# Optimization experiments

Hardware: AMD Instinct MI355X
Metric: run time of the kernel (lower is better)

Reference implementation:

```python
"""Hybrid autoregressive decoder block (DEPTH layers, here 1).

Per layer (pre-RMSNorm, plain residual adds):
  1. token mixing: RMSNorm -> ONE combined input projection whose columns are partitioned
     into two parallel head groups reading the same normalised input:
       group A (512 wide, 4 heads): mLSTM matrix memory, chunkwise-parallel with an
         exponential input gate, sigmoid forget gate and running-max stabiliser;
       group B (512 wide, 4 heads): gated linear attention (GLA) with a low-rank
         per-key-channel decay gate, chunked;
     outputs concatenated over head groups -> ONE output projection -> residual add.
  2. memory cross-attention: RMSNorm(x) queries, RMSNorm(mem) keys/values, 4 heads.
  3. squared-ReLU MLP (hidden 4*D_MODEL).
Final RMSNorm.

Inputs: x (BATCH, SEQ, D_MODEL) f32, mem (BATCH, MEM_LEN, D_MODEL) f32, per-layer
parameters stacked over a leading DEPTH axis, final norm gain (D_MODEL,).
Output: (BATCH, SEQ, D_MODEL).
"""
import jax, jax.numpy as jnp
from jax import lax
import numpy as np

D_MODEL = 1024
BATCH = 16
SEQ = 4096
DEPTH = 1

MEM_LEN = 256
CHUNK = 64
EPS = 1e-6
MLSTM_HEADS = 4
MLSTM_W = D_MODEL // 2
MLSTM_HD = MLSTM_W // MLSTM_HEADS
CONV_W = 4
F_BIAS_LO = 3.0
F_BIAS_HI = 6.0
GLA_HEADS = 4
GLA_WV = D_MODEL // 2
GLA_WK = GLA_WV // 2
GLA_DK = GLA_WK // GLA_HEADS
GLA_RANK = 16
GLA_TAU = 16.0
XATTN_HEADS = 4
XATTN_HD = D_MODEL // XATTN_HEADS
D_FF = 4 * D_MODEL

IN_SPLITS = [MLSTM_W, MLSTM_W, MLSTM_W, MLSTM_W, MLSTM_HEADS, MLSTM_HEADS,
             GLA_WK, GLA_WK, GLA_WV, GLA_WV, GLA_RANK]
D_IN = sum(IN_SPLITS)
IN_SPLIT_IDX = [int(c) for c in np.cumsum(IN_SPLITS)[:-1]]
MIX_W = MLSTM_W + GLA_WV


def rmsnorm(x, g):
    xf = x.astype(jnp.float32)
    y = xf * lax.rsqrt(jnp.mean(xf * xf, axis=-1, keepdims=True) + EPS)
    return y.astype(x.dtype) * g


def head_rmsnorm(h, g):
    y = h * lax.rsqrt(jnp.mean(h * h, axis=-1, keepdims=True) + EPS)
    B, S = y.shape[:2]
    return y.reshape(B, S, -1) * g.astype(jnp.float32)


def causal_conv(x, w, b):
    S = x.shape[1]
    xp = jnp.pad(x, ((0, 0), (CONV_W - 1, 0), (0, 0)))
    y = xp[:, 0:S] * w[0]
    for j in range(1, CONV_W):
        y = y + xp[:, j:j + S] * w[j]
    return y + b


def to_chunks(t, n_heads):
    B, S = t.shape[:2]
    return t.reshape(B, S // CHUNK, CHUNK, n_heads, -1).transpose(1, 0, 3, 2, 4)


def gate_chunks(t):
    B, S, H = t.shape
    return t.reshape(B, S // CHUNK, CHUNK, H).transpose(1, 0, 3, 2)


def from_chunks(t):
    NC, B, H, L, d = t.shape
    return t.transpose(1, 0, 3, 2, 4).reshape(B, NC * L, H, d)


def mlstm_chunkwise(q, k, v, log_i, log_f):
    """mLSTM: C_t = f_t C_{t-1} + i_t k_t v_t^T, n_t = f_t n_{t-1} + i_t k_t,
    h_t = (q_t C_t) / max(|q_t . n_t|, 1); stored stabilised as C = exp(m) C'.
    q,k,v: (NC, B, H, L, d) f32; log_i, log_f: (NC, B, H, L) f32."""
    NC, B, H, L, d = q.shape
    causal = jnp.tril(jnp.ones((L, L), dtype=bool))

    def step(carry, inp):
        C, n, m = carry
        qc, kc, vc, li, lf = inp
        b = jnp.cumsum(lf, axis=-1)
        D = jnp.where(causal, b[..., :, None] - b[..., None, :] + li[..., None, :], -jnp.inf)
        inter = b + m[..., None]
        m_t = jnp.maximum(jnp.max(D, axis=-1), inter)
        s = jnp.einsum('bhtd,bhsd->bhts', qc, kc) * jnp.exp(D - m_t[..., None])
        w_inter = jnp.exp(inter - m_t)
        num = (jnp.einsum('bhts,bhse->bhte', s, vc)
               + w_inter[..., None] * jnp.einsum('bhtd,bhde->bhte', qc, C))
        den = jnp.sum(s, axis=-1) + w_inter * jnp.einsum('bhtd,bhd->bht', qc, n)
        h = num / jnp.maximum(jnp.abs(den), jnp.exp(-m_t))[..., None]
        bL = b[..., -1]
        g = bL[..., None] - b + li
        m_new = jnp.maximum(bL + m, jnp.max(g, axis=-1))
        decay = jnp.exp(bL + m - m_new)
        wk = jnp.exp(g - m_new[..., None])[..., None] * kc
        C_new = decay[..., None, None] * C + jnp.einsum('bhsd,bhse->bhde', wk, vc)
        n_new = decay[..., None] * n + jnp.sum(wk, axis=2)
        return (C_new, n_new, m_new), h

    init = (jnp.zeros((B, H, d, v.shape[-1]), jnp.float32),
            jnp.zeros((B, H, d), jnp.float32),
            jnp.zeros((B, H), jnp.float32))
    _, h = lax.scan(step, init, (q, k, v, log_i, log_f))
    return h


def gla_chunkwise(q, k, v, log_a):
    """GLA: S_t = diag(a_t) S_{t-1} + k_t v_t^T, o_t = q_t S_t.
    q,k,log_a: (NC, B, H, L, dk) f32; v: (NC, B, H, L, dv) f32."""
    NC, B, H, L, dk = q.shape
    causal = jnp.tril(jnp.ones((L, L), dtype=bool))

    def step(Sst, inp):
        qc, kc, vc, la = inp
        b = jnp.cumsum(la, axis=2)
        diff = jnp.where(causal[:, :, None], b[:, :, :, None, :] - b[:, :, None, :, :], -jnp.inf)
        A = jnp.einsum('bhtd,bhsd,bhtsd->bhts', qc, kc, jnp.exp(diff))
        o = (jnp.einsum('bhts,bhse->bhte', A, vc)
             + jnp.einsum('bhtd,bhde->bhte', qc * jnp.exp(b), Sst))
        bL = b[:, :, -1]
        kw = kc * jnp.exp(bL[:, :, None] - b)
        S_new = jnp.exp(bL)[..., None] * Sst + jnp.einsum('bhsd,bhse->bhde', kw, vc)
        return S_new, o

    init = jnp.zeros((B, H, dk, v.shape[-1]), jnp.float32)
    _, o = lax.scan(step, init, (q, k, v, log_a))
    return o


def setup_inputs(seed: int = 0) -> dict:
    key = jax.random.key(seed)
    ks = jax.random.split(key, 24)
    f32 = jnp.float32

    def nrm(k, shape, scale):
        return jax.random.normal(k, shape, f32) * scale

    def gain(k, shape):
        return 1.0 + 0.01 * jax.random.normal(k, shape, f32)

    f_bias = (jnp.linspace(F_BIAS_LO, F_BIAS_HI, MLSTM_HEADS, dtype=f32)[None]
              + nrm(ks[6], (DEPTH, MLSTM_HEADS), 0.01))
    return {
        'x': nrm(ks[0], (BATCH, SEQ, D_MODEL), 1.0),
        'mem': nrm(ks[1], (BATCH, MEM_LEN, D_MODEL), 1.0),
        'mix_norm_g': gain(ks[2], (DEPTH, D_MODEL)),
        'w_in': nrm(ks[3], (DEPTH, D_MODEL, D_IN), D_MODEL ** -0.5),
        'conv_w': nrm(ks[4], (DEPTH, CONV_W, 2 * MLSTM_W), CONV_W ** -0.5),
        'conv_b': nrm(ks[5], (DEPTH, 2 * MLSTM_W), 0.01),
        'mlstm_i_b': nrm(ks[7], (DEPTH, MLSTM_HEADS), 0.1),
        'mlstm_f_b': f_bias,
        'mlstm_norm_g': gain(ks[8], (DEPTH, MLSTM_W)),
        'gla_wa2': nrm(ks[9], (DEPTH, GLA_RANK, GLA_WK), GLA_RANK ** -0.5),
        'gla_ba': nrm(ks[10], (DEPTH, GLA_WK), 0.1),
        'gla_norm_g': gain(ks[11], (DEPTH, GLA_WV)),
        'w_out': nrm(ks[12], (DEPTH, MIX_W, D_MODEL), MIX_W ** -0.5),
        'xattn_norm_g': gain(ks[13], (DEPTH, D_MODEL)),
        'mem_norm_g': gain(ks[14], (DEPTH, D_MODEL)),
        'wq_x': nrm(ks[15], (DEPTH, D_MODEL, D_MODEL), D_MODEL ** -0.5),
        'wk_x': nrm(ks[16], (DEPTH, D_MODEL, D_MODEL), D_MODEL ** -0.5),
        'wv_x': nrm(ks[17], (DEPTH, D_MODEL, D_MODEL), D_MODEL ** -0.5),
        'wo_x': nrm(ks[18], (DEPTH, D_MODEL, D_MODEL), D_MODEL ** -0.5),
        'mlp_norm_g': gain(ks[19], (DEPTH, D_MODEL)),
        'w1': nrm(ks[20], (DEPTH, D_MODEL, D_FF), D_MODEL ** -0.5),
        'w2': nrm(ks[21], (DEPTH, D_FF, D_MODEL), D_FF ** -0.5),
        'final_norm_g': gain(ks[22], (D_MODEL,)),
    }


def reference(x, mem, mix_norm_g, w_in, conv_w, conv_b, mlstm_i_b, mlstm_f_b, mlstm_norm_g,
              gla_wa2, gla_ba, gla_norm_g, w_out, xattn_norm_g, mem_norm_g, wq_x, wk_x, wv_x,
              wo_x, mlp_norm_g, w1, w2, final_norm_g):
    f32 = jnp.float32
    dt = x.dtype
    B, S, _ = x.shape
    M = mem.shape[1]
    for l in range(DEPTH):
        h = rmsnorm(x, mix_norm_g[l])
        u = h @ w_in[l]
        mq, mk, mv, mo, mi, mf, gq, gk, gv, gr, ga = jnp.split(u, IN_SPLIT_IDX, axis=-1)

        qk = jax.nn.silu(causal_conv(jnp.concatenate([mq, mk], axis=-1), conv_w[l], conv_b[l]))
        mq, mk = jnp.split(qk, 2, axis=-1)
        log_i = (mi + mlstm_i_b[l]).astype(f32)
        log_f = jax.nn.log_sigmoid((mf + mlstm_f_b[l]).astype(f32))
        h_m = mlstm_chunkwise(to_chunks((mq * MLSTM_HD ** -0.5).astype(f32), MLSTM_HEADS),
                              to_chunks(mk.astype(f32), MLSTM_HEADS),
                              to_chunks(mv.astype(f32), MLSTM_HEADS),
                              gate_chunks(log_i), gate_chunks(log_f))
        h_m = head_rmsnorm(from_chunks(h_m), mlstm_norm_g[l]).astype(dt) * jax.nn.sigmoid(mo)

        log_a = jax.nn.log_sigmoid((ga @ gla_wa2[l] + gla_ba[l]).astype(f32)) / GLA_TAU
        h_g = gla_chunkwise(to_chunks((gq * GLA_DK ** -0.5).astype(f32), GLA_HEADS),
                            to_chunks(gk.astype(f32), GLA_HEADS),
                            to_chunks(gv.astype(f32), GLA_HEADS),
                            to_chunks(log_a, GLA_HEADS))
        h_g = head_rmsnorm(from_chunks(h_g), gla_norm_g[l]).astype(dt) * jax.nn.silu(gr)

        x = x + jnp.concatenate([h_m, h_g], axis=-1) @ w_out[l]

        hq = (rmsnorm(x, xattn_norm_g[l]) @ wq_x[l]).reshape(B, S, XATTN_HEADS, XATTN_HD)
        mn = rmsnorm(mem, mem_norm_g[l])
        mk_ = (mn @ wk_x[l]).reshape(B, M, XATTN_HEADS, XATTN_HD)
        mv_ = (mn @ wv_x[l]).reshape(B, M, XATTN_HEADS, XATTN_HD)
        scores = jnp.einsum('bshd,bmhd->bhsm', hq, mk_).astype(f32) * (XATTN_HD ** -0.5)
        p = jax.nn.softmax(scores, axis=-1).astype(dt)
        att = jnp.einsum('bhsm,bmhd->bshd', p, mv_).reshape(B, S, D_MODEL)
        x = x + att @ wo_x[l]

        hm = rmsnorm(x, mlp_norm_g[l]) @ w1[l]
        x = x + jnp.square(jax.nn.relu(hm)) @ w2[l]
    return rmsnorm(x, final_norm_g)
```

## Files before the change

### kernel.hip

```cpp
#include <hip/hip_runtime.h>
#include <cstdio>
#include <cstdint>
namespace pg8 {
#define PG8_LAS __attribute__((address_space(3)))
typedef unsigned short bf16_t;
typedef short bf16x8 __attribute__((ext_vector_type(8)));
typedef float f32x4 __attribute__((ext_vector_type(4)));
typedef unsigned u32x4 __attribute__((ext_vector_type(4)));
constexpr int BM = 256, BK = 64, HALF = 128, HTB = HALF * BK * 2  , STAGE_BYTES = 8 * HTB, NXCD = 8, WGM = 8;

__host__ __device__ __forceinline__ int lds_byte(int r, int c) { const int st = (r >> 4) * 2 + (c >> 5), rr = r & 15, cc = c & 31, ob = rr * 64 + cc * 2; return st * 1024 + (ob ^ (((ob >> 9) & 1) << 5)); }
__host__ __device__ __forceinline__ void stage_rc(int b, int& R, int& C) { const int st = b / 1024, sb = b % 1024, swz = sb ^ (((sb >> 9) & 1) << 5); R = (st >> 1) * 16 + swz / 64; C = (st & 1) * 32 + (swz % 64) / 2; }
__host__ __device__ __forceinline__ int perm32(int rho) { const int n = rho >> 4, i = rho & 15; return 8 * (i >> 2) + 4 * n + (i & 3); }


struct Unit { int pm, pn; };
struct Gemm { const bf16_t* A; const bf16_t* Bt; int lda, ldb, K; };

struct StaticOrder {
    int nM, nN, nwg, G, c;
    __host__ __device__ void init(int M, int N, int G_, int c_) { nM = M / BM; nN = N / BM; nwg = nM * nN; G = G_; c = c_; }
    __host__ __device__ bool next(int i, Unit& u) const {
        const long L = (long)i * G + c; if (L >= nwg) return false;
        int wgid = (int)L; { const int q = nwg / NXCD, r = nwg % NXCD, xcd = wgid % NXCD, off = wgid / NXCD; wgid = (xcd < r ? xcd * (q + 1) : r * (q + 1) + (xcd - r) * q) + off; }
        const int nig = WGM * nN, gid = wgid / nig, fm = gid * WGM, gsz = (nM - fm) < WGM ? (nM - fm) : WGM;
        u.pm = fm + ((wgid % nig) % gsz); u.pn = (wgid % nig) / gsz; return true;
    }
    __device__ __forceinline__ const char* aptr(const Gemm& g, const Unit& u) const { return (const char*)g.A + (size_t)u.pm * BM * g.lda * 2; }
    __device__ __forceinline__ const char* bptr(const Gemm& g, const Unit& u) const { return (const char*)g.Bt + (size_t)u.pn * BM * g.ldb * 2; }
    __device__ __forceinline__ void a_ready(const Unit&) const {}
    __device__ __forceinline__ void done(const Unit&) const {}
};
template <int MODE> struct AttnOrder {
    int G, c;
    __device__ bool next(int i, Unit& u) const { const long L = (long)i * G + c; if (L >= 1024) return false; u.pm = (int)(L >> 2); u.pn = (int)(L & 3); return true; }
    __device__ __forceinline__ const char* aptr(const Gemm& g, const Unit& u) const { return (const char*)g.A + ((size_t)u.pm * 256 * 1024 + (size_t)u.pn * 256) * 2; }
    __device__ __forceinline__ const char* bptr(const Gemm& g, const Unit& u) const {
        return MODE == 0 ? (const char*)g.Bt + ((size_t)(u.pm >> 4) * 256 * 1024 + (size_t)u.pn * 256) * 2
                         : (const char*)g.Bt + ((size_t)u.pn * 256 * 4096 + (size_t)(u.pm >> 4) * 256) * 2; }
    __device__ __forceinline__ void a_ready(const Unit&) const {}
    __device__ __forceinline__ void done(const Unit&) const {}
};

__device__ __forceinline__ unsigned cvt_pk_bf16(float lo, float hi) { unsigned r; asm volatile("v_cvt_pk_bf16_f32 %0, %1, %2" : "=v"(r) : "v"(lo), "v"(hi)); return r; }
__device__ __forceinline__ float bf_lo(unsigned w) { return __uint_as_float(w << 16); }
__device__ __forceinline__ float bf_hi(unsigned w) { return __uint_as_float(w & 0xffff0000u); }

template <int RS  , int ACT, int RES, int OUTF32, int SSQ, int GATE>
struct Epi {
    static constexpr bool PERM = true, AFTER_DRAIN = false;
    void* out; int ldc; const float* rs; float scale; const void* base; float* ssp; float* gates;
    __device__ __forceinline__ void operator()(const f32x4 (&acc)[2][2][4][2], const Unit& u, int wr, int wc, int fr, int fq) const {
        const int row0 = u.pm * BM + wr * 64 + fr, col0 = u.pn * BM + wc * 32 + 8 * fq;
        const bool gate_tile = GATE && (u.pn == 14);
#pragma unroll
        for (int ai = 0; ai < 2; ++ai)
#pragma unroll
            for (int m = 0; m < 4; ++m) {
                const int r = row0 + ai * HALF + m * 16;
                float rsv = scale;
                if (RS == 1) rsv *= rs[r];
                if (RS == 2) { const f32x4* p = (const f32x4*)(rs + (size_t)r * 16); const f32x4 a = p[0], b = p[1], c = p[2], d = p[3];
                    const float s = ((a[0] + a[1]) + (a[2] + a[3])) + ((b[0] + b[1]) + (b[2] + b[3])) + ((c[0] + c[1]) + (c[2] + c[3])) + ((d[0] + d[1]) + (d[2] + d[3]));
                    rsv *= 1.0f / sqrtf(s * (1.0f / 1024.0f) + 1e-6f); }
                float ss = 0.f;
#pragma unroll
                for (int bj = 0; bj < 2; ++bj) {
                    f32x4 v0 = acc[ai][bj][m][0] * rsv, v1 = acc[ai][bj][m][1] * rsv;
                    if (ACT == 1) { v0 = __builtin_elementwise_max(v0, (f32x4){0.f, 0.f, 0.f, 0.f}); v1 = __builtin_elementwise_max(v1, (f32x4){0.f, 0.f, 0.f, 0.f}); v0 = v0 * v0; v1 = v1 * v1; }
                    const size_t off = (size_t)r * ldc + col0 + bj * HALF;
                    if (RES == 1) { const f32x4* bp = (const f32x4*)((const float*)base + off); v0 = v0 + bp[0]; v1 = v1 + bp[1]; }
                    if (RES == 2) { const u32x4 w = *(const u32x4*)((const bf16_t*)base + off);
                        v0 = v0 + (f32x4){bf_lo(w.x), bf_hi(w.x), bf_lo(w.y), bf_hi(w.y)}; v1 = v1 + (f32x4){bf_lo(w.z), bf_hi(w.z), bf_lo(w.w), bf_hi(w.w)}; }
                    if (SSQ) ss += ((v0[0] * v0[0] + v0[1] * v0[1]) + (v0[2] * v0[2] + v0[3] * v0[3])) + ((v1[0] * v1[0] + v1[1] * v1[1]) + (v1[2] * v1[2] + v1[3] * v1[3]));
                    if (gate_tile) { if (bj == 0 && wc == 0 && fq < 3) { f32x4* gp = (f32x4*)(gates + (size_t)r * 32 + 8 * fq); gp[0] = v0; gp[1] = v1; } }
                    else if (OUTF32) { f32x4* op = (f32x4*)((float*)out + off); op[0] = v0; op[1] = v1; }
                    else { u32x4 w; w.x = cvt_pk_bf16(v0[0], v0[1]); w.y = cvt_pk_bf16(v0[2], v0[3]); w.z = cvt_pk_bf16(v1[0], v1[1]); w.w = cvt_pk_bf16(v1[2], v1[3]);
                        *(u32x4*)((bf16_t*)out + off) = w; }
                }
                if (SSQ) { ss += __shfl_xor(ss, 16); ss += __shfl_xor(ss, 32); if (fq == 0) ssp[(size_t)r * 16 + u.pn * 4 + wc] = ss; }
                if (RS == 2 || RES != 0) asm volatile("" ::: "memory");
            }
    }
};

template <class Epi, class Sched, bool ALIGN_EPI = false, bool SP2 = false>
__device__ __forceinline__ void gemm_phase(PG8_LAS unsigned char* lds, const Gemm g, const Sched& S, const Epi& E) {
    const int tid = threadIdx.x, wid = __builtin_amdgcn_readfirstlane(tid >> 6), lane = tid & 63, wr = wid >> 2, wc = wid & 3, fr = lane & 15, fq = lane >> 4;
    const int K = g.K, nt = K / BK;
    unsigned voffA[2], voffB[2];
#pragma unroll
    for (int i = 0; i < 2; ++i) { int R, C; stage_rc(tid * 16 + i * 8192, R, C); const int Rb = Epi::PERM ? ((R & ~31) + perm32(R & 31)) : R;
        voffA[i] = (unsigned)(R * g.lda + C) * 2u; voffB[i] = (unsigned)(Rb * g.ldb + C) * 2u; }
    const size_t kstep = (size_t)(BK * 2);
    const size_t hstepA = (size_t)HALF * g.lda * 2, hstepB = (size_t)HALF * g.ldb * 2;
    const unsigned ldsw = (unsigned)wid * 1024u;
    const int aoff = lds_byte(wr * 64 + fr, fq * 8), boff = lds_byte(wc * 32 + fr, fq * 8);
#define PG8_SA(b, h) (((b) * 2 + (h)) * HTB)
#define PG8_SB(b, h) ((4 + (b) * 2 + (h)) * HTB)
#define PG8_STAGE(bufoff, gbase, voff) do { _Pragma("unroll") for (int _i = 0; _i < 2; ++_i) \
        __builtin_amdgcn_global_load_lds((const unsigned*)((const char*)(gbase) + (voff)[_i]), (PG8_LAS unsigned*)(lds + (bufoff) + ldsw + _i * 8192), 16, 0, 0); } while (0)
#define PG8_LDA(dst, b, h) do { _Pragma("unroll") for (int m = 0; m < 4; ++m) _Pragma("unroll") for (int k = 0; k < 2; ++k) dst[m][k] = *(const PG8_LAS bf16x8*)(lds + PG8_SA(b, h) + aoff + m * 2048 + k * 1024); } while (0)
#define PG8_LDB(dst, b, h) do { _Pragma("unroll") for (int n = 0; n < 2; ++n) _Pragma("unroll") for (int k = 0; k < 2; ++k) dst[n][k] = *(const PG8_LAS bf16x8*)(lds + PG8_SB(b, h) + boff + n * 2048 + k * 1024); } while (0)
#define PG8_MMA(ai, bj, At, Bt) do { __builtin_amdgcn_s_setprio(1); _Pragma("unroll") for (int m = 0; m < 4; ++m) _Pragma("unroll") for (int n = 0; n < 2; ++n) _Pragma("unroll") for (int k = 0; k < 2; ++k) \
        acc[ai][bj][m][n] = __builtin_amdgcn_mfma_f32_16x16x32_bf16(Bt[n][k], At[m][k], acc[ai][bj][m][n], 0, 0, 0); __builtin_amdgcn_s_setprio(0); } while (0)
#define PG8_WAIT_V(n) asm volatile("s_waitcnt vmcnt(" #n ")" ::: "memory")
#define PG8_WAIT_L(n) asm volatile("s_waitcnt lgkmcnt(" #n ")" ::: "memory")
#define PG8_BAR __builtin_amdgcn_s_barrier()
#define PG8_SCHED __builtin_amdgcn_sched_barrier(0)
    Unit cur, nxt; int ui = 0;
    if (!S.next(0, cur)) return;
    f32x4 acc[2][2][4][2];
#pragma unroll
    for (int a = 0; a < 2; ++a)
#pragma unroll
        for (int b = 0; b < 2; ++b)
#pragma unroll
            for (int m = 0; m < 4; ++m)
#pragma unroll
                for (int n = 0; n < 2; ++n) acc[a][b][m][n] = (f32x4){0.f, 0.f, 0.f, 0.f};
    bf16x8 At[4][2], B0[2][2], B1[2][2];
    const char* cA = S.aptr(g, cur); const char* cB = S.bptr(g, cur);
    S.a_ready(cur);
    if constexpr (SP2) {
        PG8_STAGE(PG8_SB(0, 0), cB, voffB); PG8_STAGE(PG8_SB(0, 1), cB + hstepB, voffB); PG8_STAGE(PG8_SA(0, 0), cA, voffA); PG8_STAGE(PG8_SA(0, 1), cA + hstepA, voffA);
        if (wr == 1) PG8_BAR;
        PG8_WAIT_V(2); PG8_BAR;
        PG8_STAGE(PG8_SB(1, 0), cB + kstep, voffB); PG8_STAGE(PG8_SA(1, 0), cA + kstep, voffA); PG8_STAGE(PG8_SB(1, 1), cB + hstepB + kstep, voffB);
        PG8_WAIT_V(6); PG8_BAR;
    } else {
        PG8_STAGE(PG8_SB(0, 0), cB, voffB); PG8_STAGE(PG8_SA(0, 0), cA, voffA); PG8_STAGE(PG8_SB(0, 1), cB + hstepB, voffB); PG8_STAGE(PG8_SA(0, 1), cA + hstepA, voffA);
        if (wr == 1) PG8_BAR;
        PG8_WAIT_V(4); PG8_BAR;
        PG8_STAGE(PG8_SB(1, 0), cB + kstep, voffB); PG8_STAGE(PG8_SA(1, 0), cA + kstep, voffA); PG8_STAGE(PG8_SB(1, 1), cB + hstepB + kstep, voffB);
        PG8_WAIT_V(6); PG8_BAR;
    }
    for (;;) {
        const bool has_next = S.next(ui + 1, nxt);
        const char* nA = has_next ? S.aptr(g, nxt) : cA; const char* nB = has_next ? S.bptr(g, nxt) : cB;
        _Pragma("unroll 1") for (int t = 0; t < nt; t += 2) {
            const bool last = (t == nt - 2);
            const char* a1 = cA + (size_t)(t + 1) * kstep;
            const char* a2 = last ? nA : cA + (size_t)(t + 2) * kstep; const char* b2 = last ? nB : cB + (size_t)(t + 2) * kstep;
            const char* a3 = a2 + kstep; const char* b3 = b2 + kstep;
            if (last && has_next) S.a_ready(nxt);
            if constexpr (SP2) {
            PG8_LDB(B0, 0, 0); PG8_LDB(B1, 0, 1); PG8_SCHED; PG8_LDA(At, 0, 0); PG8_STAGE(PG8_SA(1, 1), a1 + hstepA, voffA);
            PG8_WAIT_V(8); PG8_WAIT_L(0); PG8_BAR; PG8_MMA(0, 0, At, B0); PG8_MMA(0, 1, At, B1); PG8_BAR; PG8_SCHED;
            PG8_LDA(At, 0, 1); PG8_STAGE(PG8_SB(0, 0), b2, voffB); PG8_STAGE(PG8_SB(0, 1), b2 + hstepB, voffB); PG8_STAGE(PG8_SA(0, 0), a2, voffA);
            PG8_WAIT_V(8); PG8_WAIT_L(0); PG8_BAR; PG8_MMA(1, 0, At, B0); PG8_MMA(1, 1, At, B1); PG8_BAR; PG8_SCHED;
            PG8_LDB(B0, 1, 0); PG8_LDB(B1, 1, 1); PG8_SCHED; PG8_LDA(At, 1, 0); PG8_STAGE(PG8_SA(0, 1), a2 + hstepA, voffA);
            PG8_WAIT_V(8); PG8_WAIT_L(0); PG8_BAR; PG8_MMA(0, 0, At, B0); PG8_MMA(0, 1, At, B1); PG8_BAR; PG8_SCHED;
            PG8_LDA(At, 1, 1); PG8_STAGE(PG8_SB(1, 0), b3, voffB); PG8_STAGE(PG8_SB(1, 1), b3 + hstepB, voffB); PG8_STAGE(PG8_SA(1, 0), a3, voffA);
            PG8_WAIT_V(8); PG8_WAIT_L(0); PG8_BAR; PG8_MMA(1, 0, At, B0); PG8_MMA(1, 1, At, B1); PG8_BAR; PG8_SCHED;
            } else {
            PG8_LDB(B0, 0, 0); PG8_SCHED; PG8_LDA(At, 0, 0); PG8_STAGE(PG8_SA(1, 1), a1 + hstepA, voffA);
            PG8_WAIT_L(8); PG8_BAR; PG8_WAIT_L(0); PG8_MMA(0, 0, At, B0); PG8_BAR; PG8_SCHED;
            PG8_LDB(B1, 0, 1); PG8_STAGE(PG8_SB(0, 0), b2, voffB);
            PG8_BAR; PG8_WAIT_L(0); PG8_MMA(0, 1, At, B1); PG8_BAR;
            PG8_LDA(At, 0, 1); PG8_STAGE(PG8_SA(0, 0), a2, voffA);
            PG8_BAR; PG8_WAIT_L(0); PG8_MMA(1, 0, At, B0); PG8_BAR; PG8_SCHED;
            PG8_STAGE(PG8_SB(0, 1), b2 + hstepB, voffB);
            PG8_WAIT_V(6); PG8_BAR; PG8_MMA(1, 1, At, B1); PG8_BAR;
            PG8_LDB(B0, 1, 0); PG8_SCHED; PG8_LDA(At, 1, 0); PG8_STAGE(PG8_SA(0, 1), a2 + hstepA, voffA);
            PG8_WAIT_L(8); PG8_BAR; PG8_WAIT_L(0); PG8_MMA(0, 0, At, B0); PG8_BAR; PG8_SCHED;
            PG8_LDB(B1, 1, 1); PG8_STAGE(PG8_SB(1, 0), b3, voffB);
            PG8_BAR; PG8_WAIT_L(0); PG8_MMA(0, 1, At, B1); PG8_BAR;
            PG8_LDA(At, 1, 1); PG8_STAGE(PG8_SA(1, 0), a3, voffA);
            PG8_BAR; PG8_WAIT_L(0); PG8_MMA(1, 0, At, B0); PG8_BAR; PG8_SCHED;
            PG8_STAGE(PG8_SB(1, 1), b3 + hstepB, voffB);
            PG8_WAIT_V(6); PG8_BAR; PG8_MMA(1, 1, At, B1); PG8_BAR;
            }
        }
        if constexpr (ALIGN_EPI) { if (wr == 0) PG8_BAR; }
        if constexpr (!Epi::AFTER_DRAIN) { E(acc, cur, wr, wc, fr, fq); S.done(cur); }
        if (!has_next) break;
#pragma unroll
        for (int a = 0; a < 2; ++a)
#pragma unroll
            for (int b = 0; b < 2; ++b)
#pragma unroll
                for (int m = 0; m < 4; ++m)
#pragma unroll
                    for (int n = 0; n < 2; ++n) acc[a][b][m][n] = (f32x4){0.f, 0.f, 0.f, 0.f};
        cur = nxt; cA = nA; cB = nB; ++ui;
        if constexpr (ALIGN_EPI) { if (wr == 1) PG8_BAR; }
    }
    PG8_WAIT_V(0);
    if constexpr (!ALIGN_EPI) { if (wr == 0) PG8_BAR; }
    PG8_BAR;
    if constexpr (Epi::AFTER_DRAIN) { E.fused(acc, cur, wr, wc, fr, fq, lds, wid, lane); S.done(cur); }
#undef PG8_SA
#undef PG8_SB
#undef PG8_STAGE
#undef PG8_LDA
#undef PG8_LDB
#undef PG8_MMA
#undef PG8_WAIT_V
#undef PG8_WAIT_L
#undef PG8_BAR
#undef PG8_SCHED
}
}

constexpr int NWAVES = 8;
constexpr int BATCH = 16, SEQ = 4096, DM = 1024, T = BATCH * SEQ, MEML = 256, TMEM = BATCH * MEML, DFF = 4096, NU = 3584, NINP = 3840;
constexpr float EPS = 1e-6f;
constexpr size_t MiB = 1u << 20;
constexpr size_t WS_CTL = 0, CTL_ZERO_BYTES = 1 * MiB;
constexpr size_t WS_WIN = 2 * MiB, WS_WOUT = 10 * MiB, WS_WQ = 12 * MiB, WS_WK = 14 * MiB, WS_WV = 16 * MiB, WS_WO = 18 * MiB, WS_W1 = 20 * MiB, WS_W2 = 28 * MiB;
constexpr size_t WS_MEMN = 36 * MiB, WS_KB = 44 * MiB, WS_VT = 52 * MiB, WS_RSTD0 = 60 * MiB, WS_SSP1 = 61 * MiB, WS_SSP2 = 65 * MiB, WS_SSP3 = 69 * MiB;
constexpr size_t WS_GATES = 73 * MiB, WS_LI = 81 * MiB, WS_BF = 82 * MiB, WS_EBL = 83 * MiB;
constexpr size_t WS_XB = 96 * MiB, WS_X1 = 96 * MiB, WS_U = 224 * MiB, WS_QM = 672 * MiB, WS_KM = 736 * MiB, WS_QG = 800 * MiB, WS_KG = 832 * MiB, WS_KW = 864 * MiB;
constexpr size_t WS_HM = 896 * MiB, WS_X2 = 896 * MiB, WS_HQ = 224 * MiB, WS_P = 352 * MiB, WS_ATT = 480 * MiB, WS_HID = 224 * MiB, WS_END = 1024 * MiB;
constexpr size_t WS_NST = 84 * MiB, WS_KS = 86 * MiB, WS_MST = 88 * MiB, WS_BLM = 88 * MiB + 65536, WS_GMX = 88 * MiB + 131072, WS_CT = 96 * MiB;
constexpr size_t DO_KWM = 0, DO_ST = 64 * MiB;
constexpr int CW_BAR = 4096;
constexpr int LDS_BYTES = 163840, MISC_OFF = LDS_BYTES - 512;

#define LAS __attribute__((address_space(3)))
typedef unsigned short bf16;
typedef unsigned v4u __attribute__((ext_vector_type(4)));
typedef unsigned v2u __attribute__((ext_vector_type(2)));
typedef float f32x4 __attribute__((ext_vector_type(4)));
#define LDS_WAIT() asm volatile("s_waitcnt lgkmcnt(0)" ::: "memory")
__device__ __forceinline__ unsigned f2bf(float f) { unsigned u = __builtin_bit_cast(unsigned, f); return (u + 0x7fffu + ((u >> 16) & 1u)) >> 16; }
__device__ __forceinline__ unsigned pk2(float lo, float hi) { return f2bf(lo) | (f2bf(hi) << 16); }
__device__ __forceinline__ float bf2f(bf16 v) { return __uint_as_float((unsigned)v << 16); }
__device__ __forceinline__ float wave_sum(float v) {
#pragma unroll
    for (int o = 1; o < 64; o <<= 1) v += __shfl_xor(v, o);
    return v;
}
__device__ __forceinline__ float wave_max(float v) {
#pragma unroll
    for (int o = 1; o < 64; o <<= 1) v = fmaxf(v, __shfl_xor(v, o));
    return v;
}
__device__ __forceinline__ float logsig(float x) { return fminf(x, 0.f) - log1pf(expf(-fabsf(x))); }

#define XB_TMO      128
#define XB_XCNT(j)  (256  + 64 * (j))
#define XB_XSUB(j)  (1280 + 64 * (j))
#define XB_XGEN(j)  (2304 + 64 * (j))
#define XB_TOP      3328
#define XB_TOPGEN   3392
#define XCD_BAR_WORDS 3456
#define XB_SPIN_CAP (1u << 18)

__device__ __forceinline__ unsigned xb_ld(unsigned* p)              { return __hip_atomic_load(p, __ATOMIC_RELAXED, __HIP_MEMORY_SCOPE_AGENT); }
__device__ __forceinline__ unsigned xb_add(unsigned* p, unsigned v) { return __hip_atomic_fetch_add(p, v, __ATOMIC_RELAXED, __HIP_MEMORY_SCOPE_AGENT); }
__device__ __forceinline__ unsigned xb_xcc_id() { return (unsigned)__builtin_amdgcn_s_getreg((3 << 11) | 20) & 0xFu; }
#define XB_SPIN(cond, bar) do { unsigned _sp = 0; while (cond) { __builtin_amdgcn_s_sleep(1); \
    if ((++_sp & 255u) == 0u) { if (xb_ld(&(bar)[XB_TMO])) break; if (_sp > XB_SPIN_CAP) { atomicAdd(&(bar)[XB_TMO], 1u); break; } } } } while (0)

struct XcdBarrier {
    unsigned* bar; unsigned x;
    volatile LAS unsigned* st;
};

__device__ __forceinline__ XcdBarrier xcd_barrier_post(unsigned* bar, volatile LAS unsigned* st) {
    XcdBarrier b; b.bar = bar; b.x = xb_xcc_id(); b.st = st;
    if (threadIdx.x == 0) (void)xb_add(&bar[XB_XCNT(b.x)], 1u);
    return b;
}
__device__ __forceinline__ void xcd_barrier_complete(unsigned* bar, unsigned x, unsigned& nloc, unsigned& nx) {
    const unsigned G = gridDim.x * gridDim.y * gridDim.z;
    unsigned sum, cnt, mine, sp = 0u;
    for (;;) {
        sum = 0u; cnt = 0u; mine = 0u;
#pragma unroll
        for (unsigned j = 0; j < 16; ++j) { const unsigned c = xb_ld(&bar[XB_XCNT(j)]); sum += c; cnt += (c > 0u) ? 1u : 0u; mine = (j == x) ? c : mine; }
        if (sum == G) break;
        __builtin_amdgcn_s_sleep(1);
        if ((++sp & 255u) == 0u) { if (xb_ld(&bar[XB_TMO])) break; if (sp > XB_SPIN_CAP) { atomicAdd(&bar[XB_TMO], 1u); break; } }
    }
    nloc = mine > 0u ? mine : 1u; nx = cnt > 0u ? cnt : 1u;
}

__device__ __forceinline__ void xcd_barrier(const XcdBarrier& b) {
    asm volatile("s_waitcnt vmcnt(0)" ::: "memory");
    __syncthreads();
    if (threadIdx.x == 0) {
        unsigned* bar = b.bar;
        __builtin_amdgcn_s_waitcnt(0);
        unsigned nloc = b.st[0], nx = b.st[1];
        if (nloc == 0u) { xcd_barrier_complete(bar, b.x, nloc, nx); b.st[0] = nloc; b.st[1] = nx; }
        const unsigned old = xb_add(&bar[XB_XSUB(b.x)], 1u);
        const unsigned gen = old / nloc;
        if (old + 1u == (gen + 1u) * nloc) {
            __builtin_amdgcn_fence(__ATOMIC_RELEASE, "agent");
            asm volatile("s_waitcnt vmcnt(0)" ::: "memory");
            const unsigned og = xb_add(&bar[XB_TOP], 1u);
            const unsigned tg = og / nx;
            if (og + 1u == (tg + 1u) * nx) xb_add(&bar[XB_TOPGEN], 1u);
            else XB_SPIN(xb_ld(&bar[XB_TOPGEN]) == tg, bar);
            __builtin_amdgcn_fence(__ATOMIC_ACQUIRE, "agent");
            xb_add(&bar[XB_XGEN(b.x)], 1u);
            asm volatile("s_waitcnt vmcnt(0)" ::: "memory");
        } else {
            XB_SPIN(xb_ld(&bar[XB_XGEN(b.x)]) == gen, bar);
            __builtin_amdgcn_fence(__ATOMIC_ACQUIRE, "agent");
            asm volatile("s_waitcnt vmcnt(0)" ::: "memory");
        }
    }
    __syncthreads();
}

struct Args { const float* in[23]; float* out; unsigned char* ws; int ph_lo, ph_hi; };
enum { I_X = 0, I_MEM, I_MIXG, I_WIN, I_CONVW, I_CONVB, I_IB, I_FB, I_MNG, I_WA2, I_BA, I_GNG, I_WOUT, I_XAG, I_MEMG, I_WQ, I_WK, I_WV, I_WO, I_MLPG, I_W1, I_W2, I_FING };

__device__ __forceinline__ int map_col(int mode, int nd) {
    if (mode == 0) return nd;
    if (nd < 2048) return nd; if (nd < 3584) return nd + 8; if (nd < 3592) return nd - 3584 + 2048; if (nd < 3608) return nd; return -1;
}
__device__ __forceinline__ void p0_transpose_item(const float* W, int K, int N, const float* gain, bf16* WT, int ndst_blk, int mode, LAS float* scr, int item, int lane) {
    const int kb = item / ndst_blk, nb = item % ndst_blk, k0 = 64 * kb, n0 = 32 * nb;
    const int ns = map_col(mode, n0 + (lane & 31));
#pragma unroll 8
    for (int i = 0; i < 32; ++i) { const int kk = 2 * i + (lane >> 5); float v = 0.f; if (ns >= 0) { v = W[(size_t)(k0 + kk) * N + ns]; if (gain) v *= gain[k0 + kk]; } scr[kk * 33 + (lane & 31)] = v; }
    LDS_WAIT(); asm volatile("" ::: "memory");
    const int c = lane & 7;
#pragma unroll
    for (int j = 0; j < 4; ++j) { const int n = (lane >> 3) + 8 * j; const LAS float* s = scr + (8 * c) * 33 + n;
        v4u o; o.x = pk2(s[0 * 33], s[1 * 33]); o.y = pk2(s[2 * 33], s[3 * 33]); o.z = pk2(s[4 * 33], s[5 * 33]); o.w = pk2(s[6 * 33], s[7 * 33]);
        *(v4u*)(WT + (size_t)(n0 + n) * K + k0 + 8 * c) = o; }
    LDS_WAIT(); asm volatile("" ::: "memory");
}

__device__ __forceinline__ void phase_prologue(const Args& a, LAS unsigned char* lds, int G) {
    const int tid = threadIdx.x, lane = tid & 63, wave = tid >> 6;
    unsigned char* ws = a.ws;
    LAS float* scr = (LAS float*)(lds + wave * 16384);
    const int gw = blockIdx.x * NWAVES + wave, NGW = G * NWAVES;
    constexpr int I_IN = 16 * 120, I_SQ = 16 * 32, I_1 = 16 * 128, I_2 = 64 * 32;
    constexpr int NITEMS = I_IN + 5 * I_SQ + I_1 + I_2;
    for (int it = gw; it < NITEMS; it += NGW) {
        int r = it;
        if (r < I_IN) { p0_transpose_item(a.in[I_WIN], 1024, 3608, a.in[I_MIXG], (bf16*)(ws + WS_WIN), 120, 1, scr, r, lane); continue; } r -= I_IN;
        if (r < I_SQ) { p0_transpose_item(a.in[I_WOUT], 1024, 1024, nullptr, (bf16*)(ws + WS_WOUT), 32, 0, scr, r, lane); continue; } r -= I_SQ;
        if (r < I_SQ) { p0_transpose_item(a.in[I_WQ], 1024, 1024, a.in[I_XAG], (bf16*)(ws + WS_WQ), 32, 0, scr, r, lane); continue; } r -= I_SQ;
        if (r < I_SQ) { p0_transpose_item(a.in[I_WK], 1024, 1024, a.in[I_MEMG], (bf16*)(ws + WS_WK), 32, 0, scr, r, lane); continue; } r -= I_SQ;
        if (r < I_SQ) { p0_transpose_item(a.in[I_WV], 1024, 1024, a.in[I_MEMG], (bf16*)(ws + WS_WV), 32, 0, scr, r, lane); continue; } r -= I_SQ;
        if (r < I_SQ) { p0_transpose_item(a.in[I_WO], 1024, 1024, nullptr, (bf16*)(ws + WS_WO), 32, 0, scr, r, lane); continue; } r -= I_SQ;
        if (r < I_1) { p0_transpose_item(a.in[I_W1], 1024, 4096, a.in[I_MLPG], (bf16*)(ws + WS_W1), 128, 0, scr, r, lane); continue; } r -= I_1;
        p0_transpose_item(a.in[I_W2], 4096, 1024, nullptr, (bf16*)(ws + WS_W2), 32, 0, scr, r, lane);
    }
    const float* x = a.in[I_X]; bf16* XB = (bf16*)(ws + WS_XB); float* rstd0 = (float*)(ws + WS_RSTD0);
    for (int m = gw; m < T; m += NGW) {
        const f32x4* xr = (const f32x4*)(x + (size_t)m * DM) + lane; f32x4 v[4]; float s = 0.f;
#pragma unroll
        for (int j = 0; j < 4; ++j) { v[j] = xr[64 * j]; s += (v[j].x * v[j].x + v[j].y * v[j].y) + (v[j].z * v[j].z + v[j].w * v[j].w); }
        s = wave_sum(s);
        if (lane == 0) rstd0[m] = 1.0f / sqrtf(s * (1.0f / DM) + EPS);
        v2u* o8 = (v2u*)(XB + (size_t)m * DM) + lane;
#pragma unroll
        for (int j = 0; j < 4; ++j) o8[64 * j] = (v2u){pk2(v[j].x, v[j].y), pk2(v[j].z, v[j].w)};
    }
    const float* mem = a.in[I_MEM]; bf16* MEMN = (bf16*)(ws + WS_MEMN);
    for (int m = gw; m < TMEM; m += NGW) {
        const f32x4* xr = (const f32x4*)(mem + (size_t)m * DM) + lane; f32x4 v[4]; float s = 0.f;
#pragma unroll
        for (int j = 0; j < 4; ++j) { v[j] = xr[64 * j]; s += (v[j].x * v[j].x + v[j].y * v[j].y) + (v[j].z * v[j].z + v[j].w * v[j].w); }
        s = wave_sum(s);
        const float rs = 1.0f / sqrtf(s * (1.0f / DM) + EPS);
        v2u* o8 = (v2u*)(MEMN + (size_t)m * DM) + lane;
#pragma unroll
        for (int j = 0; j < 4; ++j) o8[64 * j] = (v2u){pk2(v[j].x * rs, v[j].y * rs), pk2(v[j].z * rs, v[j].w * rs)};
    }
}


__device__ __forceinline__ float fast_logsig(float x) { return fminf(x, 0.f) - __logf(1.0f + __expf(-fabsf(x))); }
__device__ __forceinline__ void unpack8(const v4u r, float (&o)[8]) { o[0] = pg8::bf_lo(r.x); o[1] = pg8::bf_hi(r.x); o[2] = pg8::bf_lo(r.y); o[3] = pg8::bf_hi(r.y); o[4] = pg8::bf_lo(r.z); o[5] = pg8::bf_hi(r.z); o[6] = pg8::bf_lo(r.w); o[7] = pg8::bf_hi(r.w); }
__device__ __forceinline__ v4u pack8(const float (&y)[8]) { return (v4u){pg8::cvt_pk_bf16(y[0], y[1]), pg8::cvt_pk_bf16(y[2], y[3]), pg8::cvt_pk_bf16(y[4], y[5]), pg8::cvt_pk_bf16(y[6], y[7])}; }
__device__ __forceinline__ void phase_prep(const Args& a, LAS unsigned char* lds, int G) {
    const int tid = threadIdx.x;
    unsigned char* ws = a.ws;
    const bf16* U = (const bf16*)(ws + WS_U); const float* gates = (const float*)(ws + WS_GATES);
    bf16* QM = (bf16*)(ws + WS_QM); bf16* KM = (bf16*)(ws + WS_KM); bf16* QG = (bf16*)(ws + WS_QG); bf16* KG = (bf16*)(ws + WS_KG); bf16* KW = (bf16*)(ws + WS_KW);
    bf16* KWM = (bf16*)((unsigned char*)a.out + DO_KWM);
    float* LI = (float*)(ws + WS_LI); float* BF = (float*)(ws + WS_BF); float* EBL = (float*)(ws + WS_EBL);
    float* KS = (float*)(ws + WS_KS); float* BLM = (float*)(ws + WS_BLM); float* GMX = (float*)(ws + WS_GMX);
    LAS float* gl = (LAS float*)lds;
    LAS float* LIS = gl + 64 * 32;
    LAS float* BSM = LIS + 256;
    LAS float* WGL = BSM + 256;
    LAS float* SC8 = WGL + 256;
    LAS float* BL = SC8 + 64;
    LAS float* KSP = BL + 64 * 256;
    for (int ci = blockIdx.x; ci < T / 64; ci += G) {
        const size_t t0 = (size_t)ci * 64; const bool first = (ci & 63) == 0;
        ((LAS f32x4*)gl)[tid] = ((const f32x4*)(gates + t0 * 32))[tid];
        __syncthreads();
        if (tid < 256) { const int t = tid >> 2, h = tid & 3; const float li = gl[t * 32 + h] + a.in[I_IB][h];
            LIS[t * 4 + h] = li; BSM[t * 4 + h] = fast_logsig(gl[t * 32 + 4 + h] + a.in[I_FB][h]); LI[(t0 + t) * 4 + h] = li; }
        { const int c = tid & 255, th = tid >> 8; const float* wa2 = a.in[I_WA2]; float w[16];
#pragma unroll
            for (int r = 0; r < 16; ++r) w[r] = wa2[r * 256 + c];
            const float ba = a.in[I_BA][c];
            for (int tt = 0; tt < 32; ++tt) { const int t = th * 32 + tt; float xa = ba;
#pragma unroll
                for (int r = 0; r < 16; ++r) xa += gl[t * 32 + 8 + r] * w[r];
                BL[t * 256 + c] = fast_logsig(xa) * (1.0f / 16.0f); } }
        __syncthreads();
        if (tid < 4) { const int h = tid; float run = 0.f;
            for (int t = 0; t < 64; ++t) { run += BSM[t * 4 + h]; BSM[t * 4 + h] = run; }
            float gm = -3.0e38f;
            for (int t = 0; t < 64; ++t) gm = fmaxf(gm, run - BSM[t * 4 + h] + LIS[t * 4 + h]);
            SC8[h] = run; SC8[4 + h] = gm; BLM[ci * 4 + h] = run; GMX[ci * 4 + h] = gm; }
        if (tid >= 256) { const int c = tid - 256; float run = 0.f;
            for (int t = 0; t < 64; ++t) { run += BL[t * 256 + c]; BL[t * 256 + c] = run; } }
        __syncthreads();
        if (tid < 256) { const int t = tid >> 2, h = tid & 3; const float bt = BSM[t * 4 + h];
            WGL[t * 4 + h] = __expf(SC8[h] - bt + LIS[t * 4 + h] - SC8[4 + h]); BF[(t0 + t) * 4 + h] = bt; }
        __syncthreads();
        {
            const int cg = tid & 127, tg = tid >> 7, c0 = cg * 8, tl0 = tg * 16;
            const float* cw = a.in[I_CONVW]; const float* cb = a.in[I_CONVB];
            float w0[8], w1[8], w2[8], w3[8], bb[8], xm3[8], xm2[8], xm1[8], ksum[8];
#pragma unroll
            for (int i = 0; i < 8; ++i) { w0[i] = cw[c0 + i]; w1[i] = cw[1024 + c0 + i]; w2[i] = cw[2048 + c0 + i]; w3[i] = cw[3072 + c0 + i]; bb[i] = cb[c0 + i]; ksum[i] = 0.f; }
            { v4u r3 = {0, 0, 0, 0}, r2 = {0, 0, 0, 0}, r1 = {0, 0, 0, 0};
              if (tl0 > 0 || !first) { r3 = *(const v4u*)(U + (t0 + tl0 - 3) * NU + c0); r2 = *(const v4u*)(U + (t0 + tl0 - 2) * NU + c0); r1 = *(const v4u*)(U + (t0 + tl0 - 1) * NU + c0); }
              unpack8(r3, xm3); unpack8(r2, xm2); unpack8(r1, xm1); }
            const bool isq = c0 < 512; const int hk = (c0 - 512) >> 7;
            for (int tt = 0; tt < 16; ++tt) {
                const size_t t = t0 + tl0 + tt;
                float xc[8], y[8]; unpack8(*(const v4u*)(U + t * NU + c0), xc);
#pragma unroll
                for (int i = 0; i < 8; ++i) { const float v = bb[i] + w0[i] * xm3[i] + w1[i] * xm2[i] + w2[i] * xm1[i] + w3[i] * xc[i]; y[i] = v / (1.0f + __expf(-v)); xm3[i] = xm2[i]; xm2[i] = xm1[i]; xm1[i] = xc[i]; }
                if (isq) {
#pragma unroll
                    for (int i = 0; i < 8; ++i) y[i] *= 0.08838834764831845f;
                    *(v4u*)(QM + t * 512 + c0) = pack8(y);
                } else {
                    *(v4u*)(KM + t * 512 + (c0 - 512)) = pack8(y);
                    const float wg = WGL[(tl0 + tt) * 4 + hk];
#pragma unroll
                    for (int i = 0; i < 8; ++i) { y[i] *= wg; ksum[i] += y[i]; }
                    *(v4u*)(KWM + t * 512 + (c0 - 512)) = pack8(y);
                }
            }
            if (!isq) {
#pragma unroll
                for (int i = 0; i < 8; ++i) KSP[tg * 512 + (c0 - 512) + i] = ksum[i]; }
        }
        {
            const int c8 = (tid & 31) * 8;
#pragma unroll
            for (int i = 0; i < 4; ++i) { const int t = (tid >> 5) + 16 * i;
                float q[8], k[8], oq[8], ok[8], ow[8];
                unpack8(*(const v4u*)(U + (t0 + t) * NU + 2048 + c8), q); unpack8(*(const v4u*)(U + (t0 + t) * NU + 2304 + c8), k);
#pragma unroll
                for (int j = 0; j < 8; ++j) { const float b = BL[t * 256 + c8 + j], bL = BL[63 * 256 + c8 + j]; oq[j] = q[j] * 0.125f * __expf(b); ok[j] = k[j] * __expf(-b); ow[j] = k[j] * __expf(bL - b); }
                *(v4u*)(QG + (t0 + t) * 256 + c8) = pack8(oq); *(v4u*)(KG + (t0 + t) * 256 + c8) = pack8(ok); *(v4u*)(KW + (t0 + t) * 256 + c8) = pack8(ow);
            }
            if (tid < 256) EBL[(size_t)ci * 256 + tid] = __expf(BL[63 * 256 + tid]);
        }
        __syncthreads();
        KS[(size_t)ci * 512 + tid] = (KSP[tid] + KSP[512 + tid]) + (KSP[1024 + tid] + KSP[1536 + tid]);
        __syncthreads();
    }
}

__device__ __forceinline__ void mlstm_scalar(LAS unsigned char* lds, int b, int h, const bf16* QM, const bf16* KM, const bf16* U, const float* LI, const float* BF, const float* gnorm, bf16* HM) {
    const int tid = threadIdx.x;
    LAS bf16* qs = (LAS bf16*)lds;
    LAS bf16* ks = qs + 64 * 136;
    LAS bf16* vs = ks + 64 * 136;
    LAS float* Ss = (LAS float*)(lds + 52224);
    LAS float* Cs = (LAS float*)(lds + 68864);
    LAS float* ns = (LAS float*)(lds + 134400);
    LAS float* bs = ns + 128; LAS float* lis = bs + 64; LAS float* wint = lis + 64; LAS float* dinv = wint + 64; LAS float* wgs = dinv + 64;
    LAS float* hs = (LAS float*)lds;
    for (int i = tid; i < 128 * 128; i += 512) Cs[i] = 0.f;
    if (tid < 128) ns[tid] = 0.f;
    float m = 0.f;
    __syncthreads();
    for (int c = 0; c < 64; ++c) {
        const size_t t0 = (size_t)b * SEQ + (size_t)c * 64;
        for (int i = tid; i < 1024; i += 512) { const int t = i >> 4, cc = i & 15;
            *(LAS v4u*)(qs + t * 136 + cc * 8) = *(const v4u*)(QM + (t0 + t) * 512 + h * 128 + cc * 8);
            *(LAS v4u*)(ks + t * 136 + cc * 8) = *(const v4u*)(KM + (t0 + t) * 512 + h * 128 + cc * 8);
            *(LAS v4u*)(vs + t * 136 + cc * 8) = *(const v4u*)(U + (t0 + t) * NU + 1024 + h * 128 + cc * 8); }
        if (tid < 64) { bs[tid] = BF[(t0 + tid) * 4 + h]; lis[tid] = LI[(t0 + tid) * 4 + h]; }
        __syncthreads();
        { const int t = tid >> 3, sg = tid & 7;
            for (int i = 0; i < 8; ++i) { const int s = sg + 8 * i; if (s <= t) { float acc = 0.f; _Pragma("unroll 1") for (int d = 0; d < 128; ++d) acc += bf2f(qs[t * 136 + d]) * bf2f(ks[s * 136 + d]); Ss[t * 65 + s] = acc; } } }
        __syncthreads();
        if (tid < 64) { const int t = tid; const float bt = bs[t]; float mloc = bt + m;
            _Pragma("unroll 1") for (int s = 0; s <= t; ++s) mloc = fmaxf(mloc, bt - bs[s] + lis[s]);
            float rowsum = 0.f;
            _Pragma("unroll 1") for (int s = 0; s <= t; ++s) { const float v = Ss[t * 65 + s] * expf(bt - bs[s] + lis[s] - mloc); Ss[t * 65 + s] = v; rowsum += v; }
            const float wi = expf(bt + m - mloc); float qn = 0.f;
            _Pragma("unroll 1") for (int d = 0; d < 128; ++d) qn += bf2f(qs[t * 136 + d]) * ns[d];
            const float den = rowsum + wi * qn;
            dinv[t] = 1.0f / fmaxf(fabsf(den), expf(-mloc)); wint[t] = wi; }
        __syncthreads();
        { const int t = tid >> 3, j = tid & 7; float vals[16], qc[16];
#pragma unroll
            for (int k = 0; k < 16; ++k) { vals[k] = 0.f; qc[k] = 0.f; }
            _Pragma("unroll 1") for (int s = 0; s <= t; ++s) { const float sv = Ss[t * 65 + s];
#pragma unroll
                for (int k = 0; k < 16; ++k) vals[k] += sv * bf2f(vs[s * 136 + j * 16 + k]); }
            _Pragma("unroll 1") for (int d = 0; d < 128; ++d) { const float qd = bf2f(qs[t * 136 + d]);
#pragma unroll
                for (int k = 0; k < 16; ++k) qc[k] += qd * Cs[d * 128 + j * 16 + k]; }
            const float wi = wint[t], di = dinv[t]; float ss = 0.f;
#pragma unroll
            for (int k = 0; k < 16; ++k) { vals[k] = (vals[k] + wi * qc[k]) * di; ss += vals[k] * vals[k]; }
            ss += __shfl_xor(ss, 1); ss += __shfl_xor(ss, 2); ss += __shfl_xor(ss, 4);
            const float rstd = 1.0f / sqrtf(ss * (1.0f / 128.0f) + EPS);
#pragma unroll
            for (int k = 0; k < 16; ++k) { const int col = h * 128 + j * 16 + k; const float mo = bf2f(U[(t0 + t) * NU + 1536 + col]);
                HM[(t0 + t) * 1024 + col] = (bf16)f2bf(vals[k] * rstd * gnorm[col] * (1.0f / (1.0f + expf(-mo)))); } }
        __syncthreads();
        const float bL = bs[63]; float m_new = bL + m;
        _Pragma("unroll 1") for (int s = 0; s < 64; ++s) m_new = fmaxf(m_new, bL - bs[s] + lis[s]);
        const float decay = expf(bL + m - m_new);
        if (tid < 64) wgs[tid] = expf(bL - bs[tid] + lis[tid] - m_new);
        __syncthreads();
        { const int e = tid & 127, dg = tid >> 7;
            _Pragma("unroll 1") for (int dd = 0; dd < 32; ++dd) { const int d = dg * 32 + dd; float acc = decay * Cs[d * 128 + e];
                _Pragma("unroll 1") for (int s = 0; s < 64; ++s) acc += wgs[s] * bf2f(ks[s * 136 + d]) * bf2f(vs[s * 136 + e]);
                Cs[d * 128 + e] = acc; } }
        if (tid < 128) { const int d = tid; float acc = decay * ns[d]; _Pragma("unroll 1") for (int s = 0; s < 64; ++s) acc += wgs[s] * bf2f(ks[s * 136 + d]); ns[d] = acc; }
        m = m_new;
        __syncthreads();
    }
}
__device__ __forceinline__ void gla_scalar(LAS unsigned char* lds, int b, int h, const bf16* QG, const bf16* KG, const bf16* KW, const bf16* U, const float* EBL, const float* gnorm, bf16* HM) {
    const int tid = threadIdx.x;
    LAS bf16* qg = (LAS bf16*)lds;
    LAS bf16* kg = qg + 64 * 72; LAS bf16* kw = kg + 64 * 72;
    LAS bf16* vs = kw + 64 * 72;
    LAS float* As = (LAS float*)(lds + 45056);
    LAS float* St = (LAS float*)(lds + 61696);
    LAS float* ebl = (LAS float*)(lds + 94464);
    LAS float* hs = (LAS float*)lds;
    for (int i = tid; i < 64 * 128; i += 512) St[i] = 0.f;
    __syncthreads();
    for (int c = 0; c < 64; ++c) {
        const size_t t0 = (size_t)b * SEQ + (size_t)c * 64;
        { const int t = tid >> 3, cc = tid & 7;
            *(LAS v4u*)(qg + t * 72 + cc * 8) = *(const v4u*)(QG + (t0 + t) * 256 + h * 64 + cc * 8);
            *(LAS v4u*)(kg + t * 72 + cc * 8) = *(const v4u*)(KG + (t0 + t) * 256 + h * 64 + cc * 8);
            *(LAS v4u*)(kw + t * 72 + cc * 8) = *(const v4u*)(KW + (t0 + t) * 256 + h * 64 + cc * 8); }
        for (int i = tid; i < 1024; i += 512) { const int t = i >> 4, cc = i & 15; *(LAS v4u*)(vs + t * 136 + cc * 8) = *(const v4u*)(U + (t0 + t) * NU + 2560 + h * 128 + cc * 8); }
        if (tid < 64) ebl[tid] = EBL[((size_t)b * 64 + c) * 256 + h * 64 + tid];
        __syncthreads();
        { const int t = tid >> 3, sg = tid & 7;
            for (int i = 0; i < 8; ++i) { const int s = sg + 8 * i; if (s <= t) { float acc = 0.f; _Pragma("unroll 1") for (int d = 0; d < 64; ++d) acc += bf2f(qg[t * 72 + d]) * bf2f(kg[s * 72 + d]); As[t * 65 + s] = acc; } } }
        __syncthreads();
        { const int t = tid >> 3, j = tid & 7; float vals[16];
#pragma unroll
            for (int k = 0; k < 16; ++k) vals[k] = 0.f;
            _Pragma("unroll 1") for (int s = 0; s <= t; ++s) { const float sv = As[t * 65 + s];
#pragma unroll
                for (int k = 0; k < 16; ++k) vals[k] += sv * bf2f(vs[s * 136 + j * 16 + k]); }
            _Pragma("unroll 1") for (int d = 0; d < 64; ++d) { const float qd = bf2f(qg[t * 72 + d]);
#pragma unroll
                for (int k = 0; k < 16; ++k) vals[k] += qd * St[d * 128 + j * 16 + k]; }
            float ss = 0.f;
#pragma unroll
            for (int k = 0; k < 16; ++k) ss += vals[k] * vals[k];
            ss += __shfl_xor(ss, 1); ss += __shfl_xor(ss, 2); ss += __shfl_xor(ss, 4);
            const float rstd = 1.0f / sqrtf(ss * (1.0f / 128.0f) + EPS);
#pragma unroll
            for (int k = 0; k < 16; ++k) { const int col = h * 128 + j * 16 + k; const float gr = bf2f(U[(t0 + t) * NU + 3072 + col]);
                HM[(t0 + t) * 1024 + 512 + col] = (bf16)f2bf(vals[k] * rstd * gnorm[col] * (gr / (1.0f + expf(-gr)))); } }
        __syncthreads();
        { const int e = tid & 127, dg = tid >> 7;
            _Pragma("unroll 1") for (int dd = 0; dd < 16; ++dd) { const int d = dg * 16 + dd; float acc = ebl[d] * St[d * 128 + e];
                _Pragma("unroll 1") for (int s = 0; s < 64; ++s) acc += bf2f(kw[s * 72 + d]) * bf2f(vs[s * 136 + e]);
                St[d * 128 + e] = acc; } }
        __syncthreads();
    }
}
__device__ __forceinline__ void phase_mixers_scalar(const Args& a, LAS unsigned char* lds, int G) {
    unsigned char* ws = a.ws;
    for (int w = blockIdx.x; w < 128; w += G) {
        if (w < 64) mlstm_scalar(lds, w >> 2, w & 3, (const bf16*)(ws + WS_QM), (const bf16*)(ws + WS_KM), (const bf16*)(ws + WS_U), (const float*)(ws + WS_LI), (const float*)(ws + WS_BF), a.in[I_MNG], (bf16*)(ws + WS_HM));
        else gla_scalar(lds, (w - 64) >> 2, (w - 64) & 3, (const bf16*)(ws + WS_QG), (const bf16*)(ws + WS_KG), (const bf16*)(ws + WS_KW), (const bf16*)(ws + WS_U), (const float*)(ws + WS_EBL), a.in[I_GNG], (bf16*)(ws + WS_HM));
        __syncthreads();
    }
}
__device__ __forceinline__ void phase_softmax(const float* SC, bf16* P, int G) {
    const int lane = threadIdx.x & 63, wave = threadIdx.x >> 6, gw = blockIdx.x * NWAVES + wave, NGW = G * NWAVES;
    for (int r = gw; r < T * 4; r += NGW) {
        const f32x4 v = *((const f32x4*)(SC + (size_t)r * 256) + lane);
        const float mx = wave_max(fmaxf(fmaxf(v.x, v.y), fmaxf(v.z, v.w)));
        const float e0 = expf(v.x - mx), e1 = expf(v.y - mx), e2 = expf(v.z - mx), e3 = expf(v.w - mx);
        const float inv = 1.0f / wave_sum((e0 + e1) + (e2 + e3));
        *((v2u*)(P + (size_t)r * 256) + lane) = (v2u){pk2(e0 * inv, e1 * inv), pk2(e2 * inv, e3 * inv)};
    }
}
__device__ __forceinline__ void phase_final(float* out, const float* ssp, const float* g, int G) {
    const int lane = threadIdx.x & 63, wave = threadIdx.x >> 6, gw = blockIdx.x * NWAVES + wave, NGW = G * NWAVES;
    f32x4 gv[4];
#pragma unroll
    for (int j = 0; j < 4; ++j) gv[j] = ((const f32x4*)g)[lane + 64 * j];
    for (int m = gw; m < T; m += NGW) {
        const float s = wave_sum(lane < 16 ? ssp[(size_t)m * 16 + lane] : 0.f);
        const float rs = 1.0f / sqrtf(s * (1.0f / DM) + EPS);
        f32x4* xr = (f32x4*)(out + (size_t)m * DM) + lane;
#pragma unroll
        for (int j = 0; j < 4; ++j) { f32x4 v = xr[64 * j]; xr[64 * j] = v * rs * gv[j]; }
    }
}

typedef short bf16x8 __attribute__((ext_vector_type(8)));
typedef short s16x4 __attribute__((ext_vector_type(4)));
#define MFMA16(x, y, acc) __builtin_amdgcn_mfma_f32_16x16x32_bf16((x), (y), (acc), 0, 0, 0)
__device__ __forceinline__ bf16x8 frag_n(const LAS bf16* base, int LD, int r0, int k0, int lane) { return *(const LAS bf16x8*)(base + (r0 + (lane & 15)) * LD + k0 + 8 * (lane >> 4)); }
__device__ __forceinline__ bf16x8 frag_t(const LAS bf16* base, int LD, int k0, int n0, int lane) {
    const int g = lane >> 4, q = (lane & 15) >> 2, p = lane & 3;
    const LAS bf16* a0 = base + (k0 + 8 * g + q) * LD + n0 + 4 * p;
    const s16x4 lo = __builtin_bit_cast(s16x4, __builtin_amdgcn_ds_read_tr16_b64_v4i16((LAS s16x4*)a0));
    const s16x4 hi = __builtin_bit_cast(s16x4, __builtin_amdgcn_ds_read_tr16_b64_v4i16((LAS s16x4*)(a0 + 4 * LD)));
    return __builtin_shufflevector(lo, hi, 0, 1, 2, 3, 4, 5, 6, 7);
}

__device__ __forceinline__ void phase_chain(const Args& a, LAS unsigned char* lds, int G) {
    const int tid = threadIdx.x, lane = tid & 63, w = __builtin_amdgcn_readfirstlane(tid >> 6), g = lane >> 4;
    unsigned char* ws = a.ws;
    const bf16* U = (const bf16*)(ws + WS_U); const bf16* KWM = (const bf16*)((const unsigned char*)a.out + DO_KWM); const bf16* KW = (const bf16*)(ws + WS_KW);
    bf16* CT = (bf16*)(ws + WS_CT); bf16* ST = (bf16*)((unsigned char*)a.out + DO_ST);
    float* NST = (float*)(ws + WS_NST); float* MST = (float*)(ws + WS_MST);
    const float* KS = (const float*)(ws + WS_KS); const float* BLM = (const float*)(ws + WS_BLM); const float* GMX = (const float*)(ws + WS_GMX); const float* EBL = (const float*)(ws + WS_EBL);
    const int bx = blockIdx.x, vcu = (G % 8 == 0) ? (bx % 8) * (G / 8) + bx / 8 : bx;
    constexpr int BUF = 36864, O_KWM = 0, O_KWG = 17408, O_VM = 26624, O_VG = 31744;
    for (int wk = vcu; wk < 256; wk += G) {
        const int bh = wk >> 2, q = wk & 3, b = bh >> 2, h = bh & 3;
        const bf16* kwm_g = KWM + (size_t)b * SEQ * 512 + h * 128;
        const bf16* kwg_g = KW + (size_t)b * SEQ * 256 + h * 64;
        const bf16* v_g = U + (size_t)b * SEQ * NU + (tid < 256 ? 1024 + h * 128 + 32 * q : 2560 + h * 128 + 32 * q);
        const int r01 = tid >> 4, c01 = (tid & 15) * 8, r2 = tid >> 3, c2 = (tid & 7) * 8, r3 = (tid & 255) >> 2, c3 = (tid & 3) * 8;
        f32x4 cm[2] = {{0.f, 0.f, 0.f, 0.f}, {0.f, 0.f, 0.f, 0.f}}, cgs = {0.f, 0.f, 0.f, 0.f};
        float m = 0.f, nreg = 0.f;
        v4u p0, p1, p2, p3;
        { p0 = *(const v4u*)(kwm_g + (size_t)r01 * 512 + c01); p1 = *(const v4u*)(kwm_g + (size_t)(r01 + 32) * 512 + c01);
          p2 = *(const v4u*)(kwg_g + (size_t)r2 * 256 + c2); p3 = *(const v4u*)(v_g + (size_t)r3 * NU + c3); }
        { LAS unsigned char* Bf = lds;
          *(LAS v4u*)(Bf + O_KWM + (r01 * 136 + c01) * 2) = p0; *(LAS v4u*)(Bf + O_KWM + ((r01 + 32) * 136 + c01) * 2) = p1;
          *(LAS v4u*)(Bf + O_KWG + (r2 * 72 + c2) * 2) = p2; *(LAS v4u*)(Bf + (tid < 256 ? O_VM : O_VG) + (r3 * 40 + c3) * 2) = p3; }
        for (int c = 0; c < 64; ++c) {
            const int it = (b * 64 + c) * 4 + h;
#pragma unroll
            for (int j = 0; j < 2; ++j) *(v2u*)(CT + ((size_t)it * 128 + 32 * q + 16 * j + (lane & 15)) * 128 + 16 * w + 4 * g) = (v2u){pg8::cvt_pk_bf16(cm[j][0], cm[j][1]), pg8::cvt_pk_bf16(cm[j][2], cm[j][3])};
            *(v2u*)(ST + ((size_t)it * 128 + 32 * q + 16 * (w >> 2) + (lane & 15)) * 64 + 16 * (w & 3) + 4 * g) = (v2u){pg8::cvt_pk_bf16(cgs[0], cgs[1]), pg8::cvt_pk_bf16(cgs[2], cgs[3])};
            if (q == 0) { if (tid < 128) NST[(size_t)it * 128 + tid] = nreg; if (tid == 0) MST[it] = m; }
            if (c == 63) break;
            __syncthreads();
            const bool more = (c + 1) < 63;
            if (more) { const size_t t1 = (size_t)(c + 1) * 64;
                p0 = *(const v4u*)(kwm_g + (t1 + r01) * 512 + c01); p1 = *(const v4u*)(kwm_g + (t1 + r01 + 32) * 512 + c01);
                p2 = *(const v4u*)(kwg_g + (t1 + r2) * 256 + c2); p3 = *(const v4u*)(v_g + (t1 + r3) * NU + c3); }
            const float bL = BLM[it], gmx = GMX[it];
            const f32x4 eb = *(const f32x4*)(EBL + (size_t)(b * 64 + c) * 256 + h * 64 + 16 * (w & 3) + 4 * g);
            const float ksv = (q == 0 && tid < 128) ? KS[(size_t)(b * 64 + c) * 512 + h * 128 + tid] : 0.f;
            const LAS unsigned char* Bf = lds + (c & 1) * BUF;
            f32x4 pm0 = {0.f, 0.f, 0.f, 0.f}, pm1 = {0.f, 0.f, 0.f, 0.f}, pg = {0.f, 0.f, 0.f, 0.f};
#pragma unroll
            for (int ks = 0; ks < 2; ++ks) {
                const bf16x8 xa = frag_t((const LAS bf16*)(Bf + O_KWM), 136, 32 * ks, 16 * w, lane);
                const bf16x8 y0 = frag_t((const LAS bf16*)(Bf + O_VM), 40, 32 * ks, 0, lane), y1 = frag_t((const LAS bf16*)(Bf + O_VM), 40, 32 * ks, 16, lane);
                pm0 = MFMA16(xa, y0, pm0); pm1 = MFMA16(xa, y1, pm1);
                const bf16x8 xg = frag_t((const LAS bf16*)(Bf + O_KWG), 72, 32 * ks, 16 * (w & 3), lane);
                const bf16x8 yg = frag_t((const LAS bf16*)(Bf + O_VG), 40, 32 * ks, 16 * (w >> 2), lane);
                pg = MFMA16(xg, yg, pg);
            }
            const float m_new = fmaxf(bL + m, gmx), decay = __expf(bL + m - m_new), scale2 = __expf(gmx - m_new);
            cm[0] = cm[0] * decay + pm0 * scale2; cm[1] = cm[1] * decay + pm1 * scale2;
            cgs = cgs * eb + pg;
            nreg = nreg * decay + ksv * scale2; m = m_new;
            if (more) { LAS unsigned char* Bn = lds + ((c + 1) & 1) * BUF;
                *(LAS v4u*)(Bn + O_KWM + (r01 * 136 + c01) * 2) = p0; *(LAS v4u*)(Bn + O_KWM + ((r01 + 32) * 136 + c01) * 2) = p1;
                *(LAS v4u*)(Bn + O_KWG + (r2 * 72 + c2) * 2) = p2; *(LAS v4u*)(Bn + (tid < 256 ? O_VM : O_VG) + (r3 * 40 + c3) * 2) = p3; }
        }
        __syncthreads();
    }
}

__device__ __forceinline__ void mlstm_item(LAS unsigned char* lds, int b, int c, int h, const bf16* QM, const bf16* KM, const bf16* U, const float* LI, const float* BF,
                                           const bf16* CT, const float* NST, const float* MST, const float* gnorm, bf16* HM) {
    const int tid = threadIdx.x, lane = tid & 63, w = __builtin_amdgcn_readfirstlane(tid >> 6), g = lane >> 4;
    LAS bf16* Qs = (LAS bf16*)lds;
    LAS bf16* Ks = (LAS bf16*)(lds + 17408);
    LAS bf16* Vs = (LAS bf16*)(lds + 34816);
    LAS bf16* Cts = (LAS bf16*)(lds + 54272);
    LAS bf16* Sp = (LAS bf16*)(lds + 93440);
    LAS float* bs = (LAS float*)(lds + 102656); LAS float* lis = bs + 64; LAS float* mts = lis + 64; LAS float* wis = mts + 64;
    LAS float* H = (LAS float*)lds;
    const size_t t0 = (size_t)b * SEQ + (size_t)c * 64; const int it = (b * 64 + c) * 4 + h;
    for (int i = tid; i < 1024; i += 512) { const int t = i >> 4, cc = (i & 15) * 8;
        *(LAS v4u*)(Qs + t * 136 + cc) = *(const v4u*)(QM + (t0 + t) * 512 + h * 128 + cc);
        *(LAS v4u*)(Ks + t * 136 + cc) = *(const v4u*)(KM + (t0 + t) * 512 + h * 128 + cc);
        *(LAS v4u*)(Vs + t * 152 + cc) = *(const v4u*)(U + (t0 + t) * NU + 1024 + h * 128 + cc); }
    for (int i = tid; i < 2048; i += 512) { const int e = i >> 4, cc = (i & 15) * 8; *(LAS v4u*)(Cts + e * 136 + cc) = *(const v4u*)(CT + ((size_t)it * 128 + e) * 128 + cc); }
    if (tid < 64) { *(LAS v4u*)(Vs + tid * 152 + 128) = (v4u){0x00003F80u, 0u, 0u, 0u}; *(LAS v4u*)(Vs + tid * 152 + 136) = (v4u){0u, 0u, 0u, 0u};
        bs[tid] = BF[(t0 + tid) * 4 + h]; lis[tid] = LI[(t0 + tid) * 4 + h]; }
    if (tid < 128) Cts[128 * 136 + tid] = (bf16)f2bf(NST[(size_t)it * 128 + tid]);
    for (int i = tid; i < 15 * 16; i += 512) { const int e = 129 + (i >> 4), cc = (i & 15) * 8; *(LAS v4u*)(Cts + e * 136 + cc) = (v4u){0u, 0u, 0u, 0u}; }
    const float m_c = MST[it];
    __syncthreads();
    if (tid < 64) { const int t = tid; float mx = -3.0e38f;
        for (int s = 0; s <= t; ++s) mx = fmaxf(mx, lis[s] - bs[s]);
        const float bt = bs[t], mt = bt + fmaxf(mx, m_c); mts[t] = mt; wis[t] = __expf(bt + m_c - mt); }
    f32x4 sa[2] = {{0.f, 0.f, 0.f, 0.f}, {0.f, 0.f, 0.f, 0.f}};
    const int tt = w >> 1, si0 = 2 * (w & 1);
#pragma unroll
    for (int ks = 0; ks < 4; ++ks) { const bf16x8 y = frag_n(Qs, 136, 16 * tt, 32 * ks, lane);
#pragma unroll
        for (int j = 0; j < 2; ++j) sa[j] = MFMA16(frag_n(Ks, 136, 16 * (si0 + j), 32 * ks, lane), y, sa[j]); }
    __syncthreads();
    { const int t = 16 * tt + (lane & 15); const float bt = bs[t], mt = mts[t];
#pragma unroll
        for (int j = 0; j < 2; ++j) { const int s0 = 16 * (si0 + j) + 4 * g; float v[4];
#pragma unroll
            for (int r = 0; r < 4; ++r) { const int s = s0 + r; v[r] = (s <= t) ? sa[j][r] * __expf(bt - bs[s] + lis[s] - mt) : 0.f; }
            *(LAS v2u*)(Sp + t * 72 + s0) = (v2u){pg8::cvt_pk_bf16(v[0], v[1]), pg8::cvt_pk_bf16(v[2], v[3])}; } }
    __syncthreads();
    f32x4 a1[5], a2[5];
#pragma unroll
    for (int j = 0; j < 5; ++j) { a1[j] = (f32x4){0.f, 0.f, 0.f, 0.f}; a2[j] = (f32x4){0.f, 0.f, 0.f, 0.f}; }
    const int t2 = w & 3, e0 = (w >> 2) * 5, ne = (w >> 2) ? 4 : 5;
#pragma unroll
    for (int ks = 0; ks < 2; ++ks) { const bf16x8 y = frag_n(Sp, 72, 16 * t2, 32 * ks, lane);
#pragma unroll
        for (int j = 0; j < 5; ++j) if (j < ne) a1[j] = MFMA16(frag_t(Vs, 152, 32 * ks, 16 * (e0 + j), lane), y, a1[j]); }
#pragma unroll
    for (int ks = 0; ks < 4; ++ks) { const bf16x8 y = frag_n(Qs, 136, 16 * t2, 32 * ks, lane);
#pragma unroll
        for (int j = 0; j < 5; ++j) if (j < ne) a2[j] = MFMA16(frag_n(Cts, 136, 16 * (e0 + j), 32 * ks, lane), y, a2[j]); }
    __syncthreads();
    { const int t = 16 * t2 + (lane & 15); const float wi = wis[t];
#pragma unroll
        for (int j = 0; j < 5; ++j) if (j < ne) *(LAS f32x4*)(H + t * 148 + 16 * (e0 + j) + 4 * g) = a1[j] + a2[j] * wi; }
    __syncthreads();
    { const int t = tid >> 3, j = tid & 7; const float den = H[t * 148 + 128], dinv = 1.0f / fmaxf(fabsf(den), __expf(-mts[t]));
        float vals[16], mo[16]; float ss = 0.f;
#pragma unroll
        for (int k = 0; k < 4; ++k) { const f32x4 v = *(const LAS f32x4*)(H + t * 148 + 16 * j + 4 * k); vals[4 * k] = v[0] * dinv; vals[4 * k + 1] = v[1] * dinv; vals[4 * k + 2] = v[2] * dinv; vals[4 * k + 3] = v[3] * dinv; }
#pragma unroll
        for (int k = 0; k < 16; ++k) ss += vals[k] * vals[k];
        ss += __shfl_xor(ss, 1); ss += __shfl_xor(ss, 2); ss += __shfl_xor(ss, 4);
        const float rstd = 1.0f / sqrtf(ss * (1.0f / 128.0f) + EPS);
        const int col = h * 128 + 16 * j;
        { float t8[8]; unpack8(*(const v4u*)(U + (t0 + t) * NU + 1536 + col), t8);
#pragma unroll
          for (int k = 0; k < 8; ++k) mo[k] = t8[k];
          unpack8(*(const v4u*)(U + (t0 + t) * NU + 1536 + col + 8), t8);
#pragma unroll
          for (int k = 0; k < 8; ++k) mo[8 + k] = t8[k]; }
        float o[16];
#pragma unroll
        for (int k = 0; k < 16; ++k) o[k] = vals[k] * rstd * gnorm[col + k] / (1.0f + __expf(-mo[k]));
        float o0[8], o1[8];
#pragma unroll
        for (int k = 0; k < 8; ++k) { o0[k] = o[k]; o1[k] = o[8 + k]; }
        *(v4u*)(HM + (t0 + t) * 1024 + col) = pack8(o0); *(v4u*)(HM + (t0 + t) * 1024 + col + 8) = pack8(o1); }
    __syncthreads();
}
__device__ __forceinline__ void gla_item(LAS unsigned char* lds, int b, int c, int h, const bf16* QG, const bf16* KG, const bf16* U, const bf16* ST, const float* gnorm, bf16* HM) {
    const int tid = threadIdx.x, lane = tid & 63, w = __builtin_amdgcn_readfirstlane(tid >> 6), g = lane >> 4;
    LAS bf16* Qg = (LAS bf16*)lds;
    LAS bf16* Kg = (LAS bf16*)(lds + 9216);
    LAS bf16* Vs = (LAS bf16*)(lds + 18432);
    LAS bf16* Sts = (LAS bf16*)(lds + 35840);
    LAS bf16* Ap = (LAS bf16*)(lds + 54272);
    LAS float* H = (LAS float*)(lds + 64512);
    const size_t t0 = (size_t)b * SEQ + (size_t)c * 64; const int it = (b * 64 + c) * 4 + h;
    { const int t = tid >> 3, cc = (tid & 7) * 8;
        *(LAS v4u*)(Qg + t * 72 + cc) = *(const v4u*)(QG + (t0 + t) * 256 + h * 64 + cc);
        *(LAS v4u*)(Kg + t * 72 + cc) = *(const v4u*)(KG + (t0 + t) * 256 + h * 64 + cc); }
    for (int i = tid; i < 1024; i += 512) { const int t = i >> 4, cc = (i & 15) * 8; *(LAS v4u*)(Vs + t * 136 + cc) = *(const v4u*)(U + (t0 + t) * NU + 2560 + h * 128 + cc); }
    for (int i = tid; i < 1024; i += 512) { const int e = i >> 3, cc = (i & 7) * 8; *(LAS v4u*)(Sts + e * 72 + cc) = *(const v4u*)(ST + ((size_t)it * 128 + e) * 64 + cc); }
    __syncthreads();
    f32x4 sa[2] = {{0.f, 0.f, 0.f, 0.f}, {0.f, 0.f, 0.f, 0.f}};
    const int tt = w >> 1, si0 = 2 * (w & 1);
#pragma unroll
    for (int ks = 0; ks < 2; ++ks) { const bf16x8 y = frag_n(Qg, 72, 16 * tt, 32 * ks, lane);
#pragma unroll
        for (int j = 0; j < 2; ++j) sa[j] = MFMA16(frag_n(Kg, 72, 16 * (si0 + j), 32 * ks, lane), y, sa[j]); }
    { const int t = 16 * tt + (lane & 15);
#pragma unroll
        for (int j = 0; j < 2; ++j) { const int s0 = 16 * (si0 + j) + 4 * g; float v[4];
#pragma unroll
            for (int r = 0; r < 4; ++r) v[r] = (s0 + r <= t) ? sa[j][r] : 0.f;
            *(LAS v2u*)(Ap + t * 72 + s0) = (v2u){pg8::cvt_pk_bf16(v[0], v[1]), pg8::cvt_pk_bf16(v[2], v[3])}; } }
    __syncthreads();
    f32x4 ac[4];
#pragma unroll
    for (int j = 0; j < 4; ++j) ac[j] = (f32x4){0.f, 0.f, 0.f, 0.f};
    const int t2 = w & 3, e0 = (w >> 2) * 4;
#pragma unroll
    for (int ks = 0; ks < 2; ++ks) { const bf16x8 y = frag_n(Ap, 72, 16 * t2, 32 * ks, lane);
#pragma unroll
        for (int j = 0; j < 4; ++j) ac[j] = MFMA16(frag_t(Vs, 136, 32 * ks, 16 * (e0 + j), lane), y, ac[j]); }
#pragma unroll
    for (int ks = 0; ks < 2; ++ks) { const bf16x8 y = frag_n(Qg, 72, 16 * t2, 32 * ks, lane);
#pragma unroll
        for (int j = 0; j < 4; ++j) ac[j] = MFMA16(frag_n(Sts, 72, 16 * (e0 + j), 32 * ks, lane), y, ac[j]); }
    { const int t = 16 * t2 + (lane & 15);
#pragma unroll
        for (int j = 0; j < 4; ++j) *(LAS f32x4*)(H + t * 148 + 16 * (e0 + j) + 4 * g) = ac[j]; }
    __syncthreads();
    { const int t = tid >> 3, j = tid & 7; float vals[16], gr[16]; float ss = 0.f;
#pragma unroll
        for (int k = 0; k < 4; ++k) { const f32x4 v = *(const LAS f32x4*)(H + t * 148 + 16 * j + 4 * k); vals[4 * k] = v[0]; vals[4 * k + 1] = v[1]; vals[4 * k + 2] = v[2]; vals[4 * k + 3] = v[3]; }
#pragma unroll
        for (int k = 0; k < 16; ++k) ss += vals[k] * vals[k];
        ss += __shfl_xor(ss, 1); ss += __shfl_xor(ss, 2); ss += __shfl_xor(ss, 4);
        const float rstd = 1.0f / sqrtf(ss * (1.0f / 128.0f) + EPS);
        const int col = h * 128 + 16 * j;
        { float t8[8]; unpack8(*(const v4u*)(U + (t0 + t) * NU + 3072 + col), t8);
#pragma unroll
          for (int k = 0; k < 8; ++k) gr[k] = t8[k];
          unpack8(*(const v4u*)(U + (t0 + t) * NU + 3072 + col + 8), t8);
#pragma unroll
          for (int k = 0; k < 8; ++k) gr[8 + k] = t8[k]; }
        float o0[8], o1[8];
#pragma unroll
        for (int k = 0; k < 8; ++k) { o0[k] = vals[k] * rstd * gnorm[col + k] * gr[k] / (1.0f + __expf(-gr[k])); o1[k] = vals[8 + k] * rstd * gnorm[col + 8 + k] * gr[8 + k] / (1.0f + __expf(-gr[8 + k])); }
        *(v4u*)(HM + (t0 + t) * 1024 + 512 + col) = pack8(o0); *(v4u*)(HM + (t0 + t) * 1024 + 512 + col + 8) = pack8(o1); }
    __syncthreads();
}
__device__ __forceinline__ void phase_mixout(const Args& a, LAS unsigned char* lds, int G) {
    unsigned char* ws = a.ws;
    for (int i = blockIdx.x; i < 8192; i += G) {
        const int mode = i >> 12, r = i & 4095, h = r & 3, bc = r >> 2, b = bc >> 6, c = bc & 63;
        if (mode == 0) mlstm_item(lds, b, c, h, (const bf16*)(ws + WS_QM), (const bf16*)(ws + WS_KM), (const bf16*)(ws + WS_U), (const float*)(ws + WS_LI), (const float*)(ws + WS_BF),
                                  (const bf16*)(ws + WS_CT), (const float*)(ws + WS_NST), (const float*)(ws + WS_MST), a.in[I_MNG], (bf16*)(ws + WS_HM));
        else gla_item(lds, b, c, h, (const bf16*)(ws + WS_QG), (const bf16*)(ws + WS_KG), (const bf16*)(ws + WS_U), (const bf16*)((const unsigned char*)a.out + DO_ST), a.in[I_GNG], (bf16*)(ws + WS_HM));
    }
}

#ifndef MK_N_LAUNCHES
#define MK_N_LAUNCHES 1
#endif
constexpr int NPHASES = 14;
__global__ void __launch_bounds__(NWAVES * 64, 2) fwd_kernel(Args args) {
    extern __shared__ __attribute__((aligned(16))) unsigned char lds_raw[];
    LAS unsigned char* lds = (LAS unsigned char*)lds_raw;
    const int tid = threadIdx.x, G = gridDim.x, bid = blockIdx.x;
    unsigned char* ws = args.ws;
    volatile LAS unsigned* MISC = (volatile LAS unsigned*)(lds + MISC_OFF);
    for (int u = tid; u < (LDS_BYTES - MISC_OFF) / 4; u += NWAVES * 64) ((LAS unsigned*)(lds + MISC_OFF))[u] = 0u;
    __syncthreads();
    XcdBarrier bar; bar.bar = (unsigned*)(ws + WS_CTL) + CW_BAR; bar.x = 0; bar.st = nullptr;
    if (MK_N_LAUNCHES == 1) bar = xcd_barrier_post((unsigned*)(ws + WS_CTL) + CW_BAR, MISC + 8);
    const int lo = args.ph_lo, hi = args.ph_hi;
#ifndef PH_MASK
#define PH_MASK 0x3fff
#endif
#define IN(k) (((PH_MASK >> (k)) & 1) && lo <= (k) && (k) < hi)
#define SEAM(k) do { if (IN(k) && IN((k) + 1)) xcd_barrier(bar); } while (0)
    using namespace pg8;
    const bf16_t* XB = (const bf16_t*)(ws + WS_XB);
    if (IN(0)) { phase_prologue(args, lds, G); SEAM(0); }
    if (IN(1)) {
        { Gemm g{XB, (const bf16_t*)(ws + WS_WIN), 1024, 1024, 1024}; StaticOrder S; S.init(T, NINP, G, bid);
          typedef Epi<1, 0, 0, 0, 0, 1> E_t; E_t E{(void*)(ws + WS_U), NU, (const float*)(ws + WS_RSTD0), 1.f, nullptr, nullptr, (float*)(ws + WS_GATES)};
          gemm_phase<E_t, StaticOrder, true, true>(lds, g, S, E); }
        { Gemm g{(const bf16_t*)(ws + WS_MEMN), (const bf16_t*)(ws + WS_WK), 1024, 1024, 1024}; StaticOrder S; S.init(TMEM, 1024, G, bid);
          typedef Epi<0, 0, 0, 0, 0, 0> E_t; E_t E{(void*)(ws + WS_KB), 1024, nullptr, 1.f, nullptr, nullptr, nullptr};
          gemm_phase<E_t, StaticOrder, true, true>(lds, g, S, E); }
        { Gemm g{(const bf16_t*)(ws + WS_WV), (const bf16_t*)(ws + WS_MEMN), 1024, 1024, 1024}; StaticOrder S; S.init(1024, TMEM, G, bid);
          typedef Epi<0, 0, 0, 0, 0, 0> E_t; E_t E{(void*)(ws + WS_VT), 4096, nullptr, 1.f, nullptr, nullptr, nullptr};
          gemm_phase<E_t, StaticOrder, true, true>(lds, g, S, E); }
        SEAM(1);
    }
    if (IN(2)) { phase_prep(args, lds, G); SEAM(2); }
    if (IN(3)) { phase_chain(args, lds, G); SEAM(3); }
    if (IN(4)) { phase_mixout(args, lds, G); SEAM(4); }
    if (IN(5)) {
        Gemm g{(const bf16_t*)(ws + WS_HM), (const bf16_t*)(ws + WS_WOUT), 1024, 1024, 1024}; StaticOrder S; S.init(T, 1024, G, bid);
        typedef Epi<0, 0, 1, 0, 1, 0> E_t; E_t E{(void*)(ws + WS_X1), 1024, nullptr, 1.f, (const void*)args.in[I_X], (float*)(ws + WS_SSP1), nullptr};
        gemm_phase<E_t, StaticOrder, true, true>(lds, g, S, E); SEAM(5);
    }
    if (IN(6)) {
        Gemm g{(const bf16_t*)(ws + WS_X1), (const bf16_t*)(ws + WS_WQ), 1024, 1024, 1024}; StaticOrder S; S.init(T, 1024, G, bid);
        typedef Epi<2, 0, 0, 0, 0, 0> E_t; E_t E{(void*)(ws + WS_HQ), 1024, (const float*)(ws + WS_SSP1), 0.0625f, nullptr, nullptr, nullptr};
        gemm_phase<E_t, StaticOrder, true, true>(lds, g, S, E); SEAM(6);
    }
    if (IN(7)) {
        Gemm g{(const bf16_t*)(ws + WS_HQ), (const bf16_t*)(ws + WS_KB), 1024, 1024, 256}; AttnOrder<0> S{G, bid};
        typedef Epi<0, 0, 0, 1, 0, 0> E_t; E_t E{(void*)args.out, 1024, nullptr, 1.f, nullptr, nullptr, nullptr};
        gemm_phase<E_t, AttnOrder<0>, true, true>(lds, g, S, E); SEAM(7);
    }
    if (IN(8)) { phase_softmax(args.out, (bf16*)(ws + WS_P), G); SEAM(8); }
    if (IN(9)) {
        Gemm g{(const bf16_t*)(ws + WS_P), (const bf16_t*)(ws + WS_VT), 1024, 4096, 256}; AttnOrder<1> S{G, bid};
        typedef Epi<0, 0, 0, 0, 0, 0> E_t; E_t E{(void*)(ws + WS_ATT), 1024, nullptr, 1.f, nullptr, nullptr, nullptr};
        gemm_phase<E_t, AttnOrder<1>, true, true>(lds, g, S, E); SEAM(9);
    }
    if (IN(10)) {
        Gemm g{(const bf16_t*)(ws + WS_ATT), (const bf16_t*)(ws + WS_WO), 1024, 1024, 1024}; StaticOrder S; S.init(T, 1024, G, bid);
        typedef Epi<0, 0, 2, 0, 1, 0> E_t; E_t E{(void*)(ws + WS_X2), 1024, nullptr, 1.f, (const void*)(ws + WS_X1), (float*)(ws + WS_SSP2), nullptr};
        gemm_phase<E_t, StaticOrder, true, true>(lds, g, S, E); SEAM(10);
    }
    if (IN(11)) {
        Gemm g{(const bf16_t*)(ws + WS_X2), (const bf16_t*)(ws + WS_W1), 1024, 1024, 1024}; StaticOrder S; S.init(T, DFF, G, bid);
        typedef Epi<2, 1, 0, 0, 0, 0> E_t; E_t E{(void*)(ws + WS_HID), DFF, (const float*)(ws + WS_SSP2), 1.f, nullptr, nullptr, nullptr};
        gemm_phase<E_t, StaticOrder, true, true>(lds, g, S, E); SEAM(11);
    }
    if (IN(12)) {
        Gemm g{(const bf16_t*)(ws + WS_HID), (const bf16_t*)(ws + WS_W2), DFF, DFF, DFF}; StaticOrder S; S.init(T, 1024, G, bid);
        typedef Epi<0, 0, 2, 1, 1, 0> E_t; E_t E{(void*)args.out, 1024, nullptr, 1.f, (const void*)(ws + WS_X2), (float*)(ws + WS_SSP3), nullptr};
        gemm_phase<E_t, StaticOrder, true, true>(lds, g, S, E); SEAM(12);
    }
    if (IN(13)) phase_final(args.out, (const float*)(ws + WS_SSP3), args.in[I_FING], G);
#undef IN
#undef SEAM
}

extern "C" void kernel_launch(void* const* d_in, const int* in_sizes, int n_in, void* d_out, int out_size, void* d_ws, size_t ws_size, hipStream_t stream) {
    static int grid = 0;
    if (grid == 0) {
        if (n_in != 23 || in_sizes[0] != T * DM || out_size != T * DM || ws_size < WS_END) { fprintf(stderr, "kernel_launch: unexpected shapes (n_in %d, in0 %d, out %d, ws %zu); nothing launched\n", n_in, n_in > 0 ? in_sizes[0] : -1, out_size, ws_size); grid = -1; return; }
        int dev = 0, cus = 0;
        if (hipGetDevice(&dev) != hipSuccess || hipDeviceGetAttribute(&cus, hipDeviceAttributeMultiprocessorCount, dev) != hipSuccess) { grid = -1; return; }
        if (hipFuncSetAttribute((const void*)fwd_kernel, hipFuncAttributeMaxDynamicSharedMemorySize, LDS_BYTES) != hipSuccess) { fprintf(stderr, "kernel_launch: hipFuncSetAttribute failed\n"); grid = -1; return; }
        int per_cu = 0;
        if (hipOccupancyMaxActiveBlocksPerMultiprocessor(&per_cu, (const void*)fwd_kernel, NWAVES * 64, LDS_BYTES) != hipSuccess || per_cu < 1) fprintf(stderr, "kernel_launch: occupancy query reports %d\n", per_cu);
        (void)hipGetLastError();
        grid = cus;
    }
    if (grid < 0) return;
    (void)hipMemsetAsync((char*)d_ws + WS_CTL, 0, CTL_ZERO_BYTES, stream);
    Args a{};
    for (int i = 0; i < 23; ++i) a.in[i] = (const float*)d_in[i];
    a.out = (float*)d_out; a.ws = (unsigned char*)d_ws;
    if (MK_N_LAUNCHES == 1) { a.ph_lo = 0; a.ph_hi = NPHASES; hipLaunchKernelGGL(fwd_kernel, dim3(grid), dim3(NWAVES * 64), LDS_BYTES, stream, a); }
    else for (int p = 0; p < NPHASES; ++p) { a.ph_lo = p; a.ph_hi = p + 1; hipLaunchKernelGGL(fwd_kernel, dim3(grid), dim3(NWAVES * 64), LDS_BYTES, stream, a); }
}
```

Before: 3.123 ms.

## Drop weighted-key buffers in prep and pipeline chain loads two chunks ahead

The prep phase stops writing the gate-weighted mLSTM keys (KWM) and the GLA end-decayed keys (KW). It computes the per-chunk cumulative gate sums and maxima with wave shuffle scans instead of serial single-thread loops, and stores per-token weights (WG) and prefix maxima to the workspace. The chain phase now reads the plain keys, applies the weight to V while staging into LDS, and double-register-prefetches two chunks ahead. This removes two large intermediate writes and reads and serial scan work, at the cost of extra scale multiplies in chain, more registers, and a reordered GLA state update (the chain now multiplies by the decay after adding the new contribution). A PH_REP repeat macro is also added for phase profiling.

```diff
diff --git a/kernel.hip b/kernel.hip
--- a/kernel.hip
+++ b/kernel.hip
@@ -214,6 +214,7 @@
 constexpr size_t WS_XB = 96 * MiB, WS_X1 = 96 * MiB, WS_U = 224 * MiB, WS_QM = 672 * MiB, WS_KM = 736 * MiB, WS_QG = 800 * MiB, WS_KG = 832 * MiB, WS_KW = 864 * MiB;
 constexpr size_t WS_HM = 896 * MiB, WS_X2 = 896 * MiB, WS_HQ = 224 * MiB, WS_P = 352 * MiB, WS_ATT = 480 * MiB, WS_HID = 224 * MiB, WS_END = 1024 * MiB;
 constexpr size_t WS_NST = 84 * MiB, WS_KS = 86 * MiB, WS_MST = 88 * MiB, WS_BLM = 88 * MiB + 65536, WS_GMX = 88 * MiB + 131072, WS_CT = 96 * MiB;
+constexpr size_t WS_MXP = 89 * MiB, WS_WG = 90 * MiB;
 constexpr size_t DO_KWM = 0, DO_ST = 64 * MiB;
 constexpr int CW_BAR = 4096;
 constexpr int LDS_BYTES = 163840, MISC_OFF = LDS_BYTES - 512;
@@ -374,46 +375,51 @@
 __device__ __forceinline__ float fast_logsig(float x) { return fminf(x, 0.f) - __logf(1.0f + __expf(-fabsf(x))); }
 __device__ __forceinline__ void unpack8(const v4u r, float (&o)[8]) { o[0] = pg8::bf_lo(r.x); o[1] = pg8::bf_hi(r.x); o[2] = pg8::bf_lo(r.y); o[3] = pg8::bf_hi(r.y); o[4] = pg8::bf_lo(r.z); o[5] = pg8::bf_hi(r.z); o[6] = pg8::bf_lo(r.w); o[7] = pg8::bf_hi(r.w); }
 __device__ __forceinline__ v4u pack8(const float (&y)[8]) { return (v4u){pg8::cvt_pk_bf16(y[0], y[1]), pg8::cvt_pk_bf16(y[2], y[3]), pg8::cvt_pk_bf16(y[4], y[5]), pg8::cvt_pk_bf16(y[6], y[7])}; }
+__device__ __forceinline__ float scan_add(float v, int lane) {
+#pragma unroll
+    for (int o = 1; o < 64; o <<= 1) { const float u = __shfl_up(v, o); if (lane >= o) v += u; }
+    return v;
+}
+__device__ __forceinline__ float scan_max(float v, int lane) {
+#pragma unroll
+    for (int o = 1; o < 64; o <<= 1) { const float u = __shfl_up(v, o); if (lane >= o) v = fmaxf(v, u); }
+    return v;
+}
 __device__ __forceinline__ void phase_prep(const Args& a, LAS unsigned char* lds, int G) {
-    const int tid = threadIdx.x;
+    const int tid = threadIdx.x, lane = tid & 63, w = __builtin_amdgcn_readfirstlane(tid >> 6);
     unsigned char* ws = a.ws;
     const bf16* U = (const bf16*)(ws + WS_U); const float* gates = (const float*)(ws + WS_GATES);
-    bf16* QM = (bf16*)(ws + WS_QM); bf16* KM = (bf16*)(ws + WS_KM); bf16* QG = (bf16*)(ws + WS_QG); bf16* KG = (bf16*)(ws + WS_KG); bf16* KW = (bf16*)(ws + WS_KW);
-    bf16* KWM = (bf16*)((unsigned char*)a.out + DO_KWM);
-    float* LI = (float*)(ws + WS_LI); float* BF = (float*)(ws + WS_BF); float* EBL = (float*)(ws + WS_EBL);
+    bf16* QM = (bf16*)(ws + WS_QM); bf16* KM = (bf16*)(ws + WS_KM); bf16* QG = (bf16*)(ws + WS_QG); bf16* KG = (bf16*)(ws + WS_KG);
+    float* LI = (float*)(ws + WS_LI); float* BF = (float*)(ws + WS_BF); float* MXP = (float*)(ws + WS_MXP); float* WG = (float*)(ws + WS_WG); float* EBL = (float*)(ws + WS_EBL);
     float* KS = (float*)(ws + WS_KS); float* BLM = (float*)(ws + WS_BLM); float* GMX = (float*)(ws + WS_GMX);
     LAS float* gl = (LAS float*)lds;
-    LAS float* LIS = gl + 64 * 32;
-    LAS float* BSM = LIS + 256;
-    LAS float* WGL = BSM + 256;
-    LAS float* SC8 = WGL + 256;
-    LAS float* BL = SC8 + 64;
-    LAS float* KSP = BL + 64 * 256;
+    LAS float* WGL = gl + 64 * 33;
+    LAS float* WA = WGL + 256;
+    LAS float* BL = WA + 16 * 256;
+    LAS float* KSP = BL + 64 * 257;
+    for (int i = tid; i < 16 * 256; i += 512) WA[i] = a.in[I_WA2][i];
     for (int ci = blockIdx.x; ci < T / 64; ci += G) {
         const size_t t0 = (size_t)ci * 64; const bool first = (ci & 63) == 0;
-        ((LAS f32x4*)gl)[tid] = ((const f32x4*)(gates + t0 * 32))[tid];
-        __syncthreads();
-        if (tid < 256) { const int t = tid >> 2, h = tid & 3; const float li = gl[t * 32 + h] + a.in[I_IB][h];
-            LIS[t * 4 + h] = li; BSM[t * 4 + h] = fast_logsig(gl[t * 32 + 4 + h] + a.in[I_FB][h]); LI[(t0 + t) * 4 + h] = li; }
-        { const int c = tid & 255, th = tid >> 8; const float* wa2 = a.in[I_WA2]; float w[16];
-#pragma unroll
-            for (int r = 0; r < 16; ++r) w[r] = wa2[r * 256 + c];
-            const float ba = a.in[I_BA][c];
-            for (int tt = 0; tt < 32; ++tt) { const int t = th * 32 + tt; float xa = ba;
-#pragma unroll
-                for (int r = 0; r < 16; ++r) xa += gl[t * 32 + 8 + r] * w[r];
-                BL[t * 256 + c] = fast_logsig(xa) * (1.0f / 16.0f); } }
-        __syncthreads();
-        if (tid < 4) { const int h = tid; float run = 0.f;
-            for (int t = 0; t < 64; ++t) { run += BSM[t * 4 + h]; BSM[t * 4 + h] = run; }
-            float gm = -3.0e38f;
-            for (int t = 0; t < 64; ++t) gm = fmaxf(gm, run - BSM[t * 4 + h] + LIS[t * 4 + h]);
-            SC8[h] = run; SC8[4 + h] = gm; BLM[ci * 4 + h] = run; GMX[ci * 4 + h] = gm; }
-        if (tid >= 256) { const int c = tid - 256; float run = 0.f;
-            for (int t = 0; t < 64; ++t) { run += BL[t * 256 + c]; BL[t * 256 + c] = run; } }
-        __syncthreads();
-        if (tid < 256) { const int t = tid >> 2, h = tid & 3; const float bt = BSM[t * 4 + h];
-            WGL[t * 4 + h] = __expf(SC8[h] - bt + LIS[t * 4 + h] - SC8[4 + h]); BF[(t0 + t) * 4 + h] = bt; }
+        { const f32x4 v = ((const f32x4*)(gates + t0 * 32))[tid]; const int t = tid >> 3, c4 = (tid & 7) * 4; gl[t * 33 + c4] = v.x; gl[t * 33 + c4 + 1] = v.y; gl[t * 33 + c4 + 2] = v.z; gl[t * 33 + c4 + 3] = v.w; }
+        __syncthreads();
+        if (w == 7) {
+#pragma unroll
+            for (int h = 0; h < 4; ++h) {
+                const float li = gl[lane * 33 + h] + a.in[I_IB][h], lf = fast_logsig(gl[lane * 33 + 4 + h] + a.in[I_FB][h]);
+                const float b = scan_add(lf, lane), bL = __shfl(b, 63), gg = bL - b + li, gmax = wave_max(gg), wg = __expf(gg - gmax), mx = scan_max(li - b, lane);
+                LI[(t0 + lane) * 4 + h] = li; BF[(t0 + lane) * 4 + h] = b; MXP[(t0 + lane) * 4 + h] = mx; WG[(t0 + lane) * 4 + h] = wg; WGL[lane * 4 + h] = wg;
+                if (lane == 0) { BLM[ci * 4 + h] = bL; GMX[ci * 4 + h] = gmax; }
+            }
+        }
+        {
+            float ga[16];
+#pragma unroll
+            for (int r = 0; r < 16; ++r) ga[r] = gl[lane * 33 + 8 + r];
+            for (int cc = 0; cc < 32; ++cc) { const int c = 32 * w + cc; float xa = a.in[I_BA][c];
+#pragma unroll
+                for (int r = 0; r < 16; ++r) xa += ga[r] * WA[r * 256 + c];
+                BL[lane * 257 + c] = scan_add(fast_logsig(xa) * (1.0f / 16.0f), lane); }
+        }
         __syncthreads();
         {
             const int cg = tid & 127, tg = tid >> 7, c0 = cg * 8, tl0 = tg * 16;
@@ -425,21 +431,23 @@
               if (tl0 > 0 || !first) { r3 = *(const v4u*)(U + (t0 + tl0 - 3) * NU + c0); r2 = *(const v4u*)(U + (t0 + tl0 - 2) * NU + c0); r1 = *(const v4u*)(U + (t0 + tl0 - 1) * NU + c0); }
               unpack8(r3, xm3); unpack8(r2, xm2); unpack8(r1, xm1); }
             const bool isq = c0 < 512; const int hk = (c0 - 512) >> 7;
-            for (int tt = 0; tt < 16; ++tt) {
-                const size_t t = t0 + tl0 + tt;
-                float xc[8], y[8]; unpack8(*(const v4u*)(U + t * NU + c0), xc);
-#pragma unroll
-                for (int i = 0; i < 8; ++i) { const float v = bb[i] + w0[i] * xm3[i] + w1[i] * xm2[i] + w2[i] * xm1[i] + w3[i] * xc[i]; y[i] = v / (1.0f + __expf(-v)); xm3[i] = xm2[i]; xm2[i] = xm1[i]; xm1[i] = xc[i]; }
-                if (isq) {
-#pragma unroll
-                    for (int i = 0; i < 8; ++i) y[i] *= 0.08838834764831845f;
-                    *(v4u*)(QM + t * 512 + c0) = pack8(y);
-                } else {
-                    *(v4u*)(KM + t * 512 + (c0 - 512)) = pack8(y);
-                    const float wg = WGL[(tl0 + tt) * 4 + hk];
-#pragma unroll
-                    for (int i = 0; i < 8; ++i) { y[i] *= wg; ksum[i] += y[i]; }
-                    *(v4u*)(KWM + t * 512 + (c0 - 512)) = pack8(y);
+            bf16* dst = isq ? (QM + c0) : (KM + (c0 - 512));
+            const float qsc = isq ? 0.08838834764831845f : 1.0f;
+#pragma unroll
+            for (int tb = 0; tb < 2; ++tb) {
+                v4u rc[8];
+#pragma unroll
+                for (int i = 0; i < 8; ++i) rc[i] = *(const v4u*)(U + (t0 + tl0 + tb * 8 + i) * NU + c0);
+#pragma unroll
+                for (int tt = 0; tt < 8; ++tt) {
+                    const size_t t = t0 + tl0 + tb * 8 + tt;
+                    float xc[8], y[8]; unpack8(rc[tt], xc);
+#pragma unroll
+                    for (int i = 0; i < 8; ++i) { const float v = bb[i] + w0[i] * xm3[i] + w1[i] * xm2[i] + w2[i] * xm1[i] + w3[i] * xc[i]; y[i] = qsc * v / (1.0f + __expf(-v)); xm3[i] = xm2[i]; xm2[i] = xm1[i]; xm1[i] = xc[i]; }
+                    *(v4u*)(dst + t * 512) = pack8(y);
+                    if (!isq) { const float wg = WGL[(tl0 + tb * 8 + tt) * 4 + hk];
+#pragma unroll
+                        for (int i = 0; i < 8; ++i) ksum[i] += y[i] * wg; }
                 }
             }
             if (!isq) {
@@ -448,15 +456,17 @@
         }
         {
             const int c8 = (tid & 31) * 8;
+            v4u rq[4], rk[4];
+#pragma unroll
+            for (int i = 0; i < 4; ++i) { const int t = (tid >> 5) + 16 * i; rq[i] = *(const v4u*)(U + (t0 + t) * NU + 2048 + c8); rk[i] = *(const v4u*)(U + (t0 + t) * NU + 2304 + c8); }
 #pragma unroll
             for (int i = 0; i < 4; ++i) { const int t = (tid >> 5) + 16 * i;
-                float q[8], k[8], oq[8], ok[8], ow[8];
-                unpack8(*(const v4u*)(U + (t0 + t) * NU + 2048 + c8), q); unpack8(*(const v4u*)(U + (t0 + t) * NU + 2304 + c8), k);
-#pragma unroll
-                for (int j = 0; j < 8; ++j) { const float b = BL[t * 256 + c8 + j], bL = BL[63 * 256 + c8 + j]; oq[j] = q[j] * 0.125f * __expf(b); ok[j] = k[j] * __expf(-b); ow[j] = k[j] * __expf(bL - b); }
-                *(v4u*)(QG + (t0 + t) * 256 + c8) = pack8(oq); *(v4u*)(KG + (t0 + t) * 256 + c8) = pack8(ok); *(v4u*)(KW + (t0 + t) * 256 + c8) = pack8(ow);
+                float q[8], k[8], oq[8], ok[8]; unpack8(rq[i], q); unpack8(rk[i], k);
+#pragma unroll
+                for (int j = 0; j < 8; ++j) { const float b = BL[t * 257 + c8 + j]; oq[j] = q[j] * 0.125f * __expf(b); ok[j] = k[j] * __expf(-b); }
+                *(v4u*)(QG + (t0 + t) * 256 + c8) = pack8(oq); *(v4u*)(KG + (t0 + t) * 256 + c8) = pack8(ok);
             }
-            if (tid < 256) EBL[(size_t)ci * 256 + tid] = __expf(BL[63 * 256 + tid]);
+            if (tid < 256) EBL[(size_t)ci * 256 + tid] = __expf(BL[63 * 257 + tid]);
         }
         __syncthreads();
         KS[(size_t)ci * 512 + tid] = (KSP[tid] + KSP[512 + tid]) + (KSP[1024 + tid] + KSP[1536 + tid]);
@@ -622,63 +632,73 @@
     return __builtin_shufflevector(lo, hi, 0, 1, 2, 3, 4, 5, 6, 7);
 }
 
+
 __device__ __forceinline__ void phase_chain(const Args& a, LAS unsigned char* lds, int G) {
     const int tid = threadIdx.x, lane = tid & 63, w = __builtin_amdgcn_readfirstlane(tid >> 6), g = lane >> 4;
     unsigned char* ws = a.ws;
-    const bf16* U = (const bf16*)(ws + WS_U); const bf16* KWM = (const bf16*)((const unsigned char*)a.out + DO_KWM); const bf16* KW = (const bf16*)(ws + WS_KW);
+    const bf16* U = (const bf16*)(ws + WS_U); const bf16* KM = (const bf16*)(ws + WS_KM); const bf16* KG = (const bf16*)(ws + WS_KG);
     bf16* CT = (bf16*)(ws + WS_CT); bf16* ST = (bf16*)((unsigned char*)a.out + DO_ST);
     float* NST = (float*)(ws + WS_NST); float* MST = (float*)(ws + WS_MST);
-    const float* KS = (const float*)(ws + WS_KS); const float* BLM = (const float*)(ws + WS_BLM); const float* GMX = (const float*)(ws + WS_GMX); const float* EBL = (const float*)(ws + WS_EBL);
+    const float* KS = (const float*)(ws + WS_KS); const float* BLM = (const float*)(ws + WS_BLM); const float* GMX = (const float*)(ws + WS_GMX); const float* EBL = (const float*)(ws + WS_EBL); const float* WG = (const float*)(ws + WS_WG);
     const int bx = blockIdx.x, vcu = (G % 8 == 0) ? (bx % 8) * (G / 8) + bx / 8 : bx;
-    constexpr int BUF = 36864, O_KWM = 0, O_KWG = 17408, O_VM = 26624, O_VG = 31744;
+    constexpr int BUF = 36864, O_KM = 0, O_KG = 17408, O_VM = 26624, O_VG = 31744;
     for (int wk = vcu; wk < 256; wk += G) {
         const int bh = wk >> 2, q = wk & 3, b = bh >> 2, h = bh & 3;
-        const bf16* kwm_g = KWM + (size_t)b * SEQ * 512 + h * 128;
-        const bf16* kwg_g = KW + (size_t)b * SEQ * 256 + h * 64;
-        const bf16* v_g = U + (size_t)b * SEQ * NU + (tid < 256 ? 1024 + h * 128 + 32 * q : 2560 + h * 128 + 32 * q);
+        const bf16* km_g = KM + (size_t)b * SEQ * 512 + h * 128;
+        const bf16* kg_g = KG + (size_t)b * SEQ * 256 + h * 64;
+        const bool vm = tid < 256;
+        const bf16* v_g = U + (size_t)b * SEQ * NU + (vm ? 1024 + h * 128 + 32 * q : 2560 + h * 128 + 32 * q);
+        const float* wg_g = WG + (size_t)b * SEQ * 4 + h;
         const int r01 = tid >> 4, c01 = (tid & 15) * 8, r2 = tid >> 3, c2 = (tid & 7) * 8, r3 = (tid & 255) >> 2, c3 = (tid & 3) * 8;
         f32x4 cm[2] = {{0.f, 0.f, 0.f, 0.f}, {0.f, 0.f, 0.f, 0.f}}, cgs = {0.f, 0.f, 0.f, 0.f};
         float m = 0.f, nreg = 0.f;
-        v4u p0, p1, p2, p3;
-        { p0 = *(const v4u*)(kwm_g + (size_t)r01 * 512 + c01); p1 = *(const v4u*)(kwm_g + (size_t)(r01 + 32) * 512 + c01);
-          p2 = *(const v4u*)(kwg_g + (size_t)r2 * 256 + c2); p3 = *(const v4u*)(v_g + (size_t)r3 * NU + c3); }
-        { LAS unsigned char* Bf = lds;
-          *(LAS v4u*)(Bf + O_KWM + (r01 * 136 + c01) * 2) = p0; *(LAS v4u*)(Bf + O_KWM + ((r01 + 32) * 136 + c01) * 2) = p1;
-          *(LAS v4u*)(Bf + O_KWG + (r2 * 72 + c2) * 2) = p2; *(LAS v4u*)(Bf + (tid < 256 ? O_VM : O_VG) + (r3 * 40 + c3) * 2) = p3; }
-        for (int c = 0; c < 64; ++c) {
-            const int it = (b * 64 + c) * 4 + h;
-#pragma unroll
-            for (int j = 0; j < 2; ++j) *(v2u*)(CT + ((size_t)it * 128 + 32 * q + 16 * j + (lane & 15)) * 128 + 16 * w + 4 * g) = (v2u){pg8::cvt_pk_bf16(cm[j][0], cm[j][1]), pg8::cvt_pk_bf16(cm[j][2], cm[j][3])};
-            *(v2u*)(ST + ((size_t)it * 128 + 32 * q + 16 * (w >> 2) + (lane & 15)) * 64 + 16 * (w & 3) + 4 * g) = (v2u){pg8::cvt_pk_bf16(cgs[0], cgs[1]), pg8::cvt_pk_bf16(cgs[2], cgs[3])};
-            if (q == 0) { if (tid < 128) NST[(size_t)it * 128 + tid] = nreg; if (tid == 0) MST[it] = m; }
-            if (c == 63) break;
+        v4u pa0, pa1, pa2, pa3, pb0, pb1, pb2, pb3; float wa = 1.f, wb = 1.f;
+#define CH_LOAD(P0, P1, P2, P3, WV, cc_) do { const size_t t1_ = (size_t)(cc_) * 64; \
+            P0 = *(const v4u*)(km_g + (t1_ + r01) * 512 + c01); P1 = *(const v4u*)(km_g + (t1_ + r01 + 32) * 512 + c01); \
+            P2 = *(const v4u*)(kg_g + (t1_ + r2) * 256 + c2); P3 = *(const v4u*)(v_g + (t1_ + r3) * NU + c3); WV = vm ? wg_g[(t1_ + r3) * 4] : 1.0f; } while (0)
+#define CH_STAGE(P0, P1, P2, P3, WV, cc_) do { LAS unsigned char* Bn_ = lds + ((cc_) & 1) * BUF; \
+            *(LAS v4u*)(Bn_ + O_KM + (r01 * 136 + c01) * 2) = P0; *(LAS v4u*)(Bn_ + O_KM + ((r01 + 32) * 136 + c01) * 2) = P1; \
+            *(LAS v4u*)(Bn_ + O_KG + (r2 * 72 + c2) * 2) = P2; \
+            { float v8_[8]; unpack8(P3, v8_); _Pragma("unroll") for (int i_ = 0; i_ < 8; ++i_) v8_[i_] *= WV; *(LAS v4u*)(Bn_ + (vm ? O_VM : O_VG) + (r3 * 40 + c3) * 2) = pack8(v8_); } } while (0)
+#define CH_STEP(cc_) do { const int c_ = (cc_); const int it_ = (b * 64 + c_) * 4 + h; \
+            const float bL = BLM[it_], gmx = GMX[it_]; \
+            const f32x4 eb = *(const f32x4*)(EBL + (size_t)(b * 64 + c_) * 256 + h * 64 + 16 * (w & 3) + 4 * g); \
+            const float ksv = (q == 0 && tid < 128) ? KS[(size_t)(b * 64 + c_) * 512 + h * 128 + tid] : 0.f; \
+            const LAS unsigned char* Bf = lds + (c_ & 1) * BUF; \
+            f32x4 pm0 = {0.f, 0.f, 0.f, 0.f}, pm1 = {0.f, 0.f, 0.f, 0.f}; \
+            _Pragma("unroll") for (int ks = 0; ks < 2; ++ks) { \
+                const bf16x8 xa = frag_t((const LAS bf16*)(Bf + O_KM), 136, 32 * ks, 16 * w, lane); \
+                const bf16x8 y0 = frag_t((const LAS bf16*)(Bf + O_VM), 40, 32 * ks, 0, lane), y1 = frag_t((const LAS bf16*)(Bf + O_VM), 40, 32 * ks, 16, lane); \
+                pm0 = MFMA16(xa, y0, pm0); pm1 = MFMA16(xa, y1, pm1); \
+                const bf16x8 xg = frag_t((const LAS bf16*)(Bf + O_KG), 72, 32 * ks, 16 * (w & 3), lane); \
+                const bf16x8 yg = frag_t((const LAS bf16*)(Bf + O_VG), 40, 32 * ks, 16 * (w >> 2), lane); \
+                cgs = MFMA16(xg, yg, cgs); } \
+            const float m_new = fmaxf(bL + m, gmx), decay = __expf(bL + m - m_new), scale2 = __expf(gmx - m_new); \
+            cm[0] = cm[0] * decay + pm0 * scale2; cm[1] = cm[1] * decay + pm1 * scale2; cgs = cgs * eb; \
+            nreg = nreg * decay + ksv * scale2; m = m_new; } while (0)
+#define CH_STORE(cc_) do { const int it_ = (b * 64 + (cc_)) * 4 + h; \
+            _Pragma("unroll") for (int j = 0; j < 2; ++j) *(v2u*)(CT + ((size_t)it_ * 128 + 32 * q + 16 * j + (lane & 15)) * 128 + 16 * w + 4 * g) = (v2u){pg8::cvt_pk_bf16(cm[j][0], cm[j][1]), pg8::cvt_pk_bf16(cm[j][2], cm[j][3])}; \
+            *(v2u*)(ST + ((size_t)it_ * 128 + 32 * q + 16 * (w >> 2) + (lane & 15)) * 64 + 16 * (w & 3) + 4 * g) = (v2u){pg8::cvt_pk_bf16(cgs[0], cgs[1]), pg8::cvt_pk_bf16(cgs[2], cgs[3])}; \
+            if (q == 0) { if (tid < 128) NST[(size_t)it_ * 128 + tid] = nreg; if (tid == 0) MST[it_] = m; } } while (0)
+        CH_LOAD(pa0, pa1, pa2, pa3, wa, 0); CH_STAGE(pa0, pa1, pa2, pa3, wa, 0);
+        CH_LOAD(pa0, pa1, pa2, pa3, wa, 1); CH_LOAD(pb0, pb1, pb2, pb3, wb, 2);
+        for (int c = 0; c < 64; c += 2) {
+            CH_STORE(c);
             __syncthreads();
-            const bool more = (c + 1) < 63;
-            if (more) { const size_t t1 = (size_t)(c + 1) * 64;
-                p0 = *(const v4u*)(kwm_g + (t1 + r01) * 512 + c01); p1 = *(const v4u*)(kwm_g + (t1 + r01 + 32) * 512 + c01);
-                p2 = *(const v4u*)(kwg_g + (t1 + r2) * 256 + c2); p3 = *(const v4u*)(v_g + (t1 + r3) * NU + c3); }
-            const float bL = BLM[it], gmx = GMX[it];
-            const f32x4 eb = *(const f32x4*)(EBL + (size_t)(b * 64 + c) * 256 + h * 64 + 16 * (w & 3) + 4 * g);
-            const float ksv = (q == 0 && tid < 128) ? KS[(size_t)(b * 64 + c) * 512 + h * 128 + tid] : 0.f;
-            const LAS unsigned char* Bf = lds + (c & 1) * BUF;
-            f32x4 pm0 = {0.f, 0.f, 0.f, 0.f}, pm1 = {0.f, 0.f, 0.f, 0.f}, pg = {0.f, 0.f, 0.f, 0.f};
-#pragma unroll
-            for (int ks = 0; ks < 2; ++ks) {
-                const bf16x8 xa = frag_t((const LAS bf16*)(Bf + O_KWM), 136, 32 * ks, 16 * w, lane);
-                const bf16x8 y0 = frag_t((const LAS bf16*)(Bf + O_VM), 40, 32 * ks, 0, lane), y1 = frag_t((const LAS bf16*)(Bf + O_VM), 40, 32 * ks, 16, lane);
-                pm0 = MFMA16(xa, y0, pm0); pm1 = MFMA16(xa, y1, pm1);
-                const bf16x8 xg = frag_t((const LAS bf16*)(Bf + O_KWG), 72, 32 * ks, 16 * (w & 3), lane);
-                const bf16x8 yg = frag_t((const LAS bf16*)(Bf + O_VG), 40, 32 * ks, 16 * (w >> 2), lane);
-                pg = MFMA16(xg, yg, pg);
-            }
-            const float m_new = fmaxf(bL + m, gmx), decay = __expf(bL + m - m_new), scale2 = __expf(gmx - m_new);
-            cm[0] = cm[0] * decay + pm0 * scale2; cm[1] = cm[1] * decay + pm1 * scale2;
-            cgs = cgs * eb + pg;
-            nreg = nreg * decay + ksv * scale2; m = m_new;
-            if (more) { LAS unsigned char* Bn = lds + ((c + 1) & 1) * BUF;
-                *(LAS v4u*)(Bn + O_KWM + (r01 * 136 + c01) * 2) = p0; *(LAS v4u*)(Bn + O_KWM + ((r01 + 32) * 136 + c01) * 2) = p1;
-                *(LAS v4u*)(Bn + O_KWG + (r2 * 72 + c2) * 2) = p2; *(LAS v4u*)(Bn + (tid < 256 ? O_VM : O_VG) + (r3 * 40 + c3) * 2) = p3; }
+            CH_STAGE(pa0, pa1, pa2, pa3, wa, c + 1);
+            if (c + 3 < 63) CH_LOAD(pa0, pa1, pa2, pa3, wa, c + 3);
+            CH_STEP(c);
+            CH_STORE(c + 1);
+            if (c + 1 == 63) break;
+            __syncthreads();
+            CH_STAGE(pb0, pb1, pb2, pb3, wb, c + 2);
+            if (c + 4 < 63) CH_LOAD(pb0, pb1, pb2, pb3, wb, c + 4);
+            CH_STEP(c + 1);
         }
+#undef CH_LOAD
+#undef CH_STAGE
+#undef CH_STEP
+#undef CH_STORE
         __syncthreads();
     }
 }
@@ -856,11 +876,15 @@
 #define PH_MASK 0x3fff
 #endif
 #define IN(k) (((PH_MASK >> (k)) & 1) && lo <= (k) && (k) < hi)
+#ifndef PH_REP
+#define PH_REP 0
+#endif
+#define PHASE(k) if (IN(k)) for (int rp_ = 0; rp_ <= ((PH_REP >> (k)) & 1); ++rp_)
 #define SEAM(k) do { if (IN(k) && IN((k) + 1)) xcd_barrier(bar); } while (0)
     using namespace pg8;
     const bf16_t* XB = (const bf16_t*)(ws + WS_XB);
-    if (IN(0)) { phase_prologue(args, lds, G); SEAM(0); }
-    if (IN(1)) {
+    PHASE(0) { phase_prologue(args, lds, G); SEAM(0); }
+    PHASE(1) {
         { Gemm g{XB, (const bf16_t*)(ws + WS_WIN), 1024, 1024, 1024}; StaticOrder S; S.init(T, NINP, G, bid);
           typedef Epi<1, 0, 0, 0, 0, 1> E_t; E_t E{(void*)(ws + WS_U), NU, (const float*)(ws + WS_RSTD0), 1.f, nullptr, nullptr, (float*)(ws + WS_GATES)};
           gemm_phase<E_t, StaticOrder, true, true>(lds, g, S, E); }
@@ -872,41 +896,41 @@
           gemm_phase<E_t, StaticOrder, true, true>(lds, g, S, E); }
         SEAM(1);
     }
-    if (IN(2)) { phase_prep(args, lds, G); SEAM(2); }
-    if (IN(3)) { phase_chain(args, lds, G); SEAM(3); }
-    if (IN(4)) { phase_mixout(args, lds, G); SEAM(4); }
-    if (IN(5)) {
+    PHASE(2) { phase_prep(args, lds, G); SEAM(2); }
+    PHASE(3) { phase_chain(args, lds, G); SEAM(3); }
+    PHASE(4) { phase_mixout(args, lds, G); SEAM(4); }
+    PHASE(5) {
         Gemm g{(const bf16_t*)(ws + WS_HM), (const bf16_t*)(ws + WS_WOUT), 1024, 1024, 1024}; StaticOrder S; S.init(T, 1024, G, bid);
         typedef Epi<0, 0, 1, 0, 1, 0> E_t; E_t E{(void*)(ws + WS_X1), 1024, nullptr, 1.f, (const void*)args.in[I_X], (float*)(ws + WS_SSP1), nullptr};
         gemm_phase<E_t, StaticOrder, true, true>(lds, g, S, E); SEAM(5);
     }
-    if (IN(6)) {
+    PHASE(6) {
         Gemm g{(const bf16_t*)(ws + WS_X1), (const bf16_t*)(ws + WS_WQ), 1024, 1024, 1024}; StaticOrder S; S.init(T, 1024, G, bid);
         typedef Epi<2, 0, 0, 0, 0, 0> E_t; E_t E{(void*)(ws + WS_HQ), 1024, (const float*)(ws + WS_SSP1), 0.0625f, nullptr, nullptr, nullptr};
         gemm_phase<E_t, StaticOrder, true, true>(lds, g, S, E); SEAM(6);
     }
-    if (IN(7)) {
+    PHASE(7) {
         Gemm g{(const bf16_t*)(ws + WS_HQ), (const bf16_t*)(ws + WS_KB), 1024, 1024, 256}; AttnOrder<0> S{G, bid};
         typedef Epi<0, 0, 0, 1, 0, 0> E_t; E_t E{(void*)args.out, 1024, nullptr, 1.f, nullptr, nullptr, nullptr};
         gemm_phase<E_t, AttnOrder<0>, true, true>(lds, g, S, E); SEAM(7);
     }
-    if (IN(8)) { phase_softmax(args.out, (bf16*)(ws + WS_P), G); SEAM(8); }
-    if (IN(9)) {
+    PHASE(8) { phase_softmax(args.out, (bf16*)(ws + WS_P), G); SEAM(8); }
+    PHASE(9) {
         Gemm g{(const bf16_t*)(ws + WS_P), (const bf16_t*)(ws + WS_VT), 1024, 4096, 256}; AttnOrder<1> S{G, bid};
         typedef Epi<0, 0, 0, 0, 0, 0> E_t; E_t E{(void*)(ws + WS_ATT), 1024, nullptr, 1.f, nullptr, nullptr, nullptr};
         gemm_phase<E_t, AttnOrder<1>, true, true>(lds, g, S, E); SEAM(9);
     }
-    if (IN(10)) {
+    PHASE(10) {
         Gemm g{(const bf16_t*)(ws + WS_ATT), (const bf16_t*)(ws + WS_WO), 1024, 1024, 1024}; StaticOrder S; S.init(T, 1024, G, bid);
         typedef Epi<0, 0, 2, 0, 1, 0> E_t; E_t E{(void*)(ws + WS_X2), 1024, nullptr, 1.f, (const void*)(ws + WS_X1), (float*)(ws + WS_SSP2), nullptr};
         gemm_phase<E_t, StaticOrder, true, true>(lds, g, S, E); SEAM(10);
     }
-    if (IN(11)) {
+    PHASE(11) {
         Gemm g{(const bf16_t*)(ws + WS_X2), (const bf16_t*)(ws + WS_W1), 1024, 1024, 1024}; StaticOrder S; S.init(T, DFF, G, bid);
         typedef Epi<2, 1, 0, 0, 0, 0> E_t; E_t E{(void*)(ws + WS_HID), DFF, (const float*)(ws + WS_SSP2), 1.f, nullptr, nullptr, nullptr};
         gemm_phase<E_t, StaticOrder, true, true>(lds, g, S, E); SEAM(11);
     }
-    if (IN(12)) {
+    PHASE(12) {
         Gemm g{(const bf16_t*)(ws + WS_HID), (const bf16_t*)(ws + WS_W2), DFF, DFF, DFF}; StaticOrder S; S.init(T, 1024, G, bid);
         typedef Epi<0, 0, 2, 1, 1, 0> E_t; E_t E{(void*)args.out, 1024, nullptr, 1.f, (const void*)(ws + WS_X2), (float*)(ws + WS_SSP3), nullptr};
         gemm_phase<E_t, StaticOrder, true, true>(lds, g, S, E); SEAM(12);
```

New measurement: 3.089 ms (median of 2 runs). Within noise of the previous version (-1.1%).
